# Performance work log

Hardware: AMD Instinct MI355X
Metric: run time of the kernel (lower is better)

Reference implementation:

```python
"""One inference step of a hybrid streaming encoder trunk (DEPTH layers), run for two request groups that share all weights.

Per layer (pre-RMSNorm, plain residual adds):
  x = x + 1/2 * SwiGLU_1(RMSNorm(x))                      # macaron half-step FFN
  h = RMSNorm(x); p = h @ w_in                            # single combined input projection
      p columns = [v | c_gate | b_gate | (short-conv mixer, D_CONV each)] [u (S5 mixer, D_SSM)] [g_conv | g_ssm (D_MODEL each)]
  y_conv = (b_gate * causal_dwconv3(c_gate * v)) @ w_conv_out          # -> D_MODEL
  y_ssm  = GLU(gelu(Re(C . s_t) + D * u)),  s_t = Abar s_{t-1} + Bbar u_t  # complex-diagonal S5, groups of 16 channels
  x = x + (sigmoid(g_conv) * y_conv + sigmoid(g_ssm) * y_ssm) @ w_o
  x = x + 1/2 * SwiGLU_2(RMSNorm(x))
final RMSNorm.

Inputs:
  x_prompt      (BATCH, SEQ, D_MODEL)          first frames of new streams (no history)
  x_sample      (DEC_BATCH, DEC_SEQ, D_MODEL)  next frames of running streams
  state_conv    (DEPTH, DEC_BATCH, CONV_WIDTH-1, D_CONV)   last 2 short-conv input rows
  state_ssm_re  (DEPTH, DEC_BATCH, N_GROUPS, STATE_DIM)    real part of S5 state
  state_ssm_im  (DEPTH, DEC_BATCH, N_GROUPS, STATE_DIM)    imaginary part of S5 state
  then the weights (leading DEPTH axis except norm_final).
Returns the tuple
  (y_prompt (BATCH, SEQ, D_MODEL), y_sample (DEC_BATCH, DEC_SEQ, D_MODEL),
   conv_prompt (DEPTH, BATCH, 2, D_CONV), ssm_re_prompt (DEPTH, BATCH, N_GROUPS, STATE_DIM), ssm_im_prompt (same),
   conv_sample (DEPTH, DEC_BATCH, 2, D_CONV), ssm_re_sample (DEPTH, DEC_BATCH, N_GROUPS, STATE_DIM), ssm_im_sample (same))
"""
import math
import jax, jax.numpy as jnp
from jax import lax

D_MODEL = 1024
BATCH = 4
SEQ = 4096
DEPTH = 1
DEC_BATCH = 32
DEC_SEQ = 32

D_CONV = 1024
CONV_WIDTH = 3
D_SSM = 1024
GROUP_SIZE = 16
N_GROUPS = D_SSM // GROUP_SIZE
STATE_DIM = 64
D_FF = 2816
N_IN = 3 * D_CONV + D_SSM + 2 * D_MODEL
RMS_EPS = 1e-6
DT_MIN = 1e-3
DT_MAX = 1e-1


def rms_norm(x, g):
    xf = x.astype(jnp.float32)
    y = xf * lax.rsqrt(jnp.mean(xf * xf, axis=-1, keepdims=True) + RMS_EPS)
    return (y * g.astype(jnp.float32)).astype(x.dtype)


def swiglu(h, wg, wu, wd):
    return (jax.nn.silu(h @ wg) * (h @ wu)) @ wd


def short_conv(z, prev, w):
    L = z.shape[1]
    zp = jnp.concatenate([prev.astype(z.dtype), z], axis=1)
    out = w[0] * zp[:, 0:L]
    for k in range(1, CONV_WIDTH):
        out = out + w[k] * zp[:, k:k + L]
    return out, zp[:, L:]


def s5_scan(u, h0, lam_re, lam_im, log_step, b_re, b_im, c_re, c_im, d_skip):
    f32 = jnp.float32
    bsz, L, _ = u.shape
    uf = u.astype(f32)
    ug = uf.reshape(bsz, L, N_GROUPS, GROUP_SIZE)
    lam = lax.complex(lam_re.astype(f32), lam_im.astype(f32))
    step = jnp.exp(log_step.astype(f32))[:, None]
    lam_bar = jnp.exp(lam * step)
    b_bar = ((lam_bar - 1.0) / lam)[..., None] * lax.complex(b_re.astype(f32), b_im.astype(f32))
    bu = lax.complex(jnp.einsum('gpc,blgc->blgp', jnp.real(b_bar), ug),
                     jnp.einsum('gpc,blgc->blgp', jnp.imag(b_bar), ug))
    a = jnp.broadcast_to(lam_bar, bu.shape)

    def combine(left, right):
        a1, b1 = left
        a2, b2 = right
        return a2 * a1, a2 * b1 + b2

    a_cum, h = lax.associative_scan(combine, (a, bu), axis=1)
    if h0 is not None:
        h = h + a_cum * lax.complex(h0[0].astype(f32), h0[1].astype(f32))[:, None]
    c = lax.complex(c_re.astype(f32), c_im.astype(f32))
    y = jnp.real(jnp.einsum('gcp,blgp->blgc', c, h)).reshape(bsz, L, D_SSM)
    y = y + d_skip.astype(f32) * uf
    h_last = h[:, -1]
    return y.astype(u.dtype), jnp.real(h_last).astype(u.dtype), jnp.imag(h_last).astype(u.dtype)


def mixer(h, conv_prev, h0, w_in, w_conv, w_conv_out, lam_re, lam_im, log_step,
          b_re, b_im, c_re, c_im, d_skip, w_glu, w_o):
    proj = h @ w_in
    v, c_gate, b_gate, u, g_conv, g_ssm = jnp.split(
        proj, [D_CONV, 2 * D_CONV, 3 * D_CONV, 3 * D_CONV + D_SSM, 3 * D_CONV + D_SSM + D_MODEL], axis=-1)
    conv_out, conv_state = short_conv(c_gate * v, conv_prev, w_conv)
    y_conv = (b_gate * conv_out) @ w_conv_out
    y_s, s_re, s_im = s5_scan(u, h0, lam_re, lam_im, log_step, b_re, b_im, c_re, c_im, d_skip)
    glu = jax.nn.gelu(y_s) @ w_glu
    y_ssm = glu[..., :D_MODEL] * jax.nn.sigmoid(glu[..., D_MODEL:])
    merged = jax.nn.sigmoid(g_conv) * y_conv + jax.nn.sigmoid(g_ssm) * y_ssm
    return merged @ w_o, conv_state, s_re, s_im


def trunk(x, conv_prev, ssm_re0, ssm_im0, params):
    (norm_ffn1, w_ffn1_gate, w_ffn1_up, w_ffn1_down, norm_mix, w_in, w_conv, w_conv_out,
     ssm_lambda_re, ssm_lambda_im, ssm_log_step, ssm_b_re, ssm_b_im, ssm_c_re, ssm_c_im, ssm_d,
     w_glu, w_o, norm_ffn2, w_ffn2_gate, w_ffn2_up, w_ffn2_down, norm_final) = params
    convs, res, ims = [], [], []
    for l in range(DEPTH):
        x = x + 0.5 * swiglu(rms_norm(x, norm_ffn1[l]), w_ffn1_gate[l], w_ffn1_up[l], w_ffn1_down[l])
        if conv_prev is None:
            prev = jnp.zeros((x.shape[0], CONV_WIDTH - 1, D_CONV), x.dtype)
            h0 = None
        else:
            prev = conv_prev[l]
            h0 = (ssm_re0[l], ssm_im0[l])
        mix, cs, sre, sim = mixer(rms_norm(x, norm_mix[l]), prev, h0, w_in[l], w_conv[l], w_conv_out[l],
                                  ssm_lambda_re[l], ssm_lambda_im[l], ssm_log_step[l], ssm_b_re[l], ssm_b_im[l],
                                  ssm_c_re[l], ssm_c_im[l], ssm_d[l], w_glu[l], w_o[l])
        x = x + mix
        x = x + 0.5 * swiglu(rms_norm(x, norm_ffn2[l]), w_ffn2_gate[l], w_ffn2_up[l], w_ffn2_down[l])
        convs.append(cs)
        res.append(sre)
        ims.append(sim)
    return rms_norm(x, norm_final), jnp.stack(convs), jnp.stack(res), jnp.stack(ims)


def setup_inputs(seed: int = 0) -> dict:
    key = jax.random.key(seed)
    k = jax.random.split(key, 32)
    f32 = jnp.float32

    def nrm(i, shape, scale):
        return jax.random.normal(k[i], shape, f32) * scale

    def gain(i, shape):
        return 1.0 + 0.01 * jax.random.normal(k[i], shape, f32)

    lam_im = jnp.broadcast_to(math.pi * jnp.arange(STATE_DIM, dtype=f32), (DEPTH, N_GROUPS, STATE_DIM))
    return {
        "x_prompt": nrm(0, (BATCH, SEQ, D_MODEL), 1.0),
        "x_sample": nrm(1, (DEC_BATCH, DEC_SEQ, D_MODEL), 1.0),
        "state_conv": nrm(2, (DEPTH, DEC_BATCH, CONV_WIDTH - 1, D_CONV), 1.0),
        "state_ssm_re": nrm(3, (DEPTH, DEC_BATCH, N_GROUPS, STATE_DIM), 0.1),
        "state_ssm_im": nrm(4, (DEPTH, DEC_BATCH, N_GROUPS, STATE_DIM), 0.1),
        "norm_ffn1": gain(5, (DEPTH, D_MODEL)),
        "w_ffn1_gate": nrm(6, (DEPTH, D_MODEL, D_FF), D_MODEL ** -0.5),
        "w_ffn1_up": nrm(7, (DEPTH, D_MODEL, D_FF), D_MODEL ** -0.5),
        "w_ffn1_down": nrm(8, (DEPTH, D_FF, D_MODEL), D_FF ** -0.5),
        "norm_mix": gain(9, (DEPTH, D_MODEL)),
        "w_in": nrm(10, (DEPTH, D_MODEL, N_IN), D_MODEL ** -0.5),
        "w_conv": nrm(11, (DEPTH, CONV_WIDTH, D_CONV), CONV_WIDTH ** -0.5),
        "w_conv_out": nrm(12, (DEPTH, D_CONV, D_MODEL), D_CONV ** -0.5),
        "ssm_lambda_re": -0.5 + nrm(13, (DEPTH, N_GROUPS, STATE_DIM), 0.01),
        "ssm_lambda_im": lam_im + nrm(14, (DEPTH, N_GROUPS, STATE_DIM), 0.01),
        "ssm_log_step": jax.random.uniform(k[15], (DEPTH, N_GROUPS), f32,
                                           minval=math.log(DT_MIN), maxval=math.log(DT_MAX)),
        "ssm_b_re": nrm(16, (DEPTH, N_GROUPS, STATE_DIM, GROUP_SIZE), (2 * GROUP_SIZE) ** -0.5),
        "ssm_b_im": nrm(17, (DEPTH, N_GROUPS, STATE_DIM, GROUP_SIZE), (2 * GROUP_SIZE) ** -0.5),
        "ssm_c_re": nrm(18, (DEPTH, N_GROUPS, GROUP_SIZE, STATE_DIM), STATE_DIM ** -0.5),
        "ssm_c_im": nrm(19, (DEPTH, N_GROUPS, GROUP_SIZE, STATE_DIM), STATE_DIM ** -0.5),
        "ssm_d": nrm(20, (DEPTH, D_SSM), 1.0),
        "w_glu": nrm(21, (DEPTH, D_SSM, 2 * D_MODEL), D_SSM ** -0.5),
        "w_o": nrm(22, (DEPTH, D_MODEL, D_MODEL), D_MODEL ** -0.5),
        "norm_ffn2": gain(23, (DEPTH, D_MODEL)),
        "w_ffn2_gate": nrm(24, (DEPTH, D_MODEL, D_FF), D_MODEL ** -0.5),
        "w_ffn2_up": nrm(25, (DEPTH, D_MODEL, D_FF), D_MODEL ** -0.5),
        "w_ffn2_down": nrm(26, (DEPTH, D_FF, D_MODEL), D_FF ** -0.5),
        "norm_final": gain(27, (D_MODEL,)),
    }


def reference(x_prompt, x_sample, state_conv, state_ssm_re, state_ssm_im,
              norm_ffn1, w_ffn1_gate, w_ffn1_up, w_ffn1_down, norm_mix, w_in, w_conv, w_conv_out,
              ssm_lambda_re, ssm_lambda_im, ssm_log_step, ssm_b_re, ssm_b_im, ssm_c_re, ssm_c_im, ssm_d,
              w_glu, w_o, norm_ffn2, w_ffn2_gate, w_ffn2_up, w_ffn2_down, norm_final):
    params = (norm_ffn1, w_ffn1_gate, w_ffn1_up, w_ffn1_down, norm_mix, w_in, w_conv, w_conv_out,
              ssm_lambda_re, ssm_lambda_im, ssm_log_step, ssm_b_re, ssm_b_im, ssm_c_re, ssm_c_im, ssm_d,
              w_glu, w_o, norm_ffn2, w_ffn2_gate, w_ffn2_up, w_ffn2_down, norm_final)
    y_prompt, conv_p, ssm_re_p, ssm_im_p = trunk(x_prompt, None, None, None, params)
    y_sample, conv_s, ssm_re_s, ssm_im_s = trunk(x_sample, state_conv, state_ssm_re, state_ssm_im, params)
    return (y_prompt, y_sample, conv_p, ssm_re_p, ssm_im_p, conv_s, ssm_re_s, ssm_im_s)
```

## Files before the change

### kernel.hip

```cpp
#include <hip/hip_runtime.h>
#include <cstdio>
#include <cstdint>

#ifndef NSPLIT
#define NSPLIT 8
#endif
#ifndef PG8_SP2
#define PG8_SP2 1
#endif
#ifndef DUP_CONV
#define DUP_CONV 0
#endif
#ifndef MK_N_LAUNCHES
#define MK_N_LAUNCHES 1
#endif

constexpr int MP = 16384, MS = 1024, M = MP + MS;
constexpr int D = 1024, FF = 2816, NIN = 6144, NG = 64, NP = 64;
constexpr int SEQ = 4096, DSEQ = 32, NB = 4, NDB = 32;
constexpr float RMS_EPS = 1e-6f;
constexpr size_t O_Y = 0, O_CONVP = (size_t)M * D, O_SREP = O_CONVP + 8192, O_SIMP = O_SREP + 16384, O_CONVS = O_SIMP + 16384, O_SRES = O_CONVS + 65536, O_SIMS = O_SRES + 131072;

#define GAS __attribute__((address_space(1)))
#define LAS __attribute__((address_space(3)))
typedef unsigned short bf16_t;
typedef short bf16x8 __attribute__((ext_vector_type(8)));
typedef float f32x4 __attribute__((ext_vector_type(4)));
typedef float f32x2 __attribute__((ext_vector_type(2)));
typedef unsigned u32x4 __attribute__((ext_vector_type(4)));
typedef unsigned u32x2 __attribute__((ext_vector_type(2)));

__device__ __forceinline__ unsigned cvt_pk_bf16(float lo, float hi) { unsigned r; asm volatile("v_cvt_pk_bf16_f32 %0, %1, %2" : "=v"(r) : "v"(lo), "v"(hi)); return r; }
__device__ __forceinline__ float bf_lo(unsigned w) { return __uint_as_float(w << 16); }
__device__ __forceinline__ float bf_hi(unsigned w) { return __uint_as_float(w & 0xffff0000u); }
__device__ __forceinline__ float sigmoid_f(float v) { return __builtin_amdgcn_rcpf(1.0f + __builtin_amdgcn_exp2f(-1.4426950409f * v)); }
__device__ __forceinline__ float silu_f(float v) { return v * sigmoid_f(v); }
__device__ __forceinline__ float gelu_tanh_f(float v) { return v * sigmoid_f(1.5957691216f * (v + 0.044715f * v * v * v)); }

__device__ __forceinline__ void st16_wt(void* p, u32x4 v) { asm volatile("global_store_dwordx4 %0, %1, off sc1\n\ts_nop 1" :: "v"(p), "v"(v) : "memory"); }
#ifdef WT_STORES
__device__ __forceinline__ void st16(void* p, u32x4 v) { asm volatile("global_store_dwordx4 %0, %1, off sc1\n\ts_nop 1" :: "v"(p), "v"(v) : "memory"); }
__device__ __forceinline__ void st8(void* p, u32x2 v) { asm volatile("global_store_dwordx2 %0, %1, off sc1\n\ts_nop 1" :: "v"(p), "v"(v) : "memory"); }
#else
__device__ __forceinline__ void st16(void* p, u32x4 v) { *(u32x4*)p = v; }
__device__ __forceinline__ void st8(void* p, u32x2 v) { *(u32x2*)p = v; }
#endif

__device__ __forceinline__ u32x2 pack_unorm8(const float (&o)[8]) {
    u32x2 w = {0u, 0u};
#pragma unroll
    for (int j = 0; j < 4; ++j) { w.x = __builtin_amdgcn_cvt_pk_u8_f32(fmaf(o[j], 255.0f, 0.5f), j, w.x); w.y = __builtin_amdgcn_cvt_pk_u8_f32(fmaf(o[4 + j], 255.0f, 0.5f), j, w.y); }
    return w;
}
__device__ __forceinline__ float unorm8(unsigned w, int j) { return (float)((w >> (8 * j)) & 0xffu) * (1.0f / 255.0f); }

constexpr int RING_BYTES = 131072;
constexpr int SCR_OFF = RING_BYTES;
constexpr int LDS_BYTES = 163840;
constexpr int LDSCTL_OFF = LDS_BYTES - 512;

namespace pg8 {
constexpr int BM = 256, BK = 64, HALF = 128, HTB = HALF * BK * 2, NXCD = 8, WGM = 8;
__host__ __device__ __forceinline__ int lds_byte(int r, int c) { const int st = (r >> 4) * 2 + (c >> 5), rr = r & 15, cc = c & 31, ob = rr * 64 + cc * 2; return st * 1024 + (ob ^ (((ob >> 9) & 1) << 5)); }
__host__ __device__ __forceinline__ void stage_rc(int b, int& R, int& C) { const int st = b / 1024, sb = b % 1024, swz = sb ^ (((sb >> 9) & 1) << 5); R = (st >> 1) * 16 + swz / 64; C = (st & 1) * 32 + (swz % 64) / 2; }
__host__ __device__ __forceinline__ int perm32(int rho) { const int n = rho >> 4, i = rho & 15; return 8 * (i >> 2) + 4 * n + (i & 3); }

struct Unit { int pm, pn, kt0, nkt, part, tidx; };
struct Gemm { const bf16_t* A; const bf16_t* Bt; int M, N, K; unsigned a_rs, a_gs; };

struct StaticOrder {
    int nM, nN, nwg, G, c, nkt, ns, q, r, mp;
    __host__ __device__ __forceinline__ void init(int M_, int N_, int K_, int G_, int c_, int ns_) { nM = M_ / BM; nN = N_ / BM; nwg = nM * nN; G = G_; c = c_; nkt = K_ / BK; ns = ns_; q = nwg / G; r = nwg - q * G; mp = nM; if (ns != 8 || r == 0 || r * ns > G || nkt < 16) ns = 1; }
    __host__ __device__ __forceinline__ bool init_tailpanels(int M_, int N_, int K_, int G_, int c_, int tp) { nM = M_ / BM; nN = N_ / BM; nwg = nM * nN; G = G_; c = c_; nkt = K_ / BK; ns = 8; mp = nM - tp;
        q = (mp * nN) / G; r = tp * nN; return (mp * nN == q * G) && (r * ns <= G) && nkt >= 16; }
    __host__ __device__ __forceinline__ void tile(int L, Unit& u) const {
        const int nm = mp, nw = mp * nN;
        if (L >= nw) { const int j = L - nw; u.pm = mp + j / nN; u.pn = j % nN; return; }
        int wgid = L; { const int qq = nw / NXCD, rr = nw % NXCD, xcd = wgid % NXCD, off = wgid / NXCD; wgid = (xcd < rr ? xcd * (qq + 1) : rr * (qq + 1) + (xcd - rr) * qq) + off; }
        const int nig = WGM * nN, gid = wgid / nig, fm = gid * WGM, gsz = (nm - fm) < WGM ? (nm - fm) : WGM;
        u.pm = fm + ((wgid % nig) % gsz); u.pn = (wgid % nig) / gsz;
    }
    __device__ __forceinline__ void after_unit(int, int) const {}
    __host__ __device__ __forceinline__ bool next(int i, Unit& u) const {
        u.kt0 = 0; u.nkt = nkt; u.part = -1; u.tidx = 0;
        if (ns > 1) {
            const bool has_tail = c < r * ns;
            if (has_tail && i == 0) { u.tidx = c / ns; u.part = c % ns; tile(q * G + u.tidx, u);
                const int pairs = nkt / 2, p0 = u.part * pairs / ns, p1 = (u.part + 1) * pairs / ns; u.kt0 = 2 * p0; u.nkt = 2 * (p1 - p0); return true; }
            const int j = has_tail ? i - 1 : i; if (j >= q) return false;
            tile(j * G + c, u); return true; }
        const long L = (long)i * G + c; if (L >= nwg) return false;
        tile((int)L, u); return true;
    }
};

constexpr int ZF_N1 = 12;
struct ZFirstOrder {
    StaticOrder A, B; int nA, nB, G, c, nkt, last_a; unsigned* done;
    __device__ __forceinline__ void init(int G_, int c_, unsigned* done_) { G = G_; c = c_; done = done_; A.init(M, ZF_N1 * BM, D, G_, c_, 1); B.init(M, (NIN / BM - ZF_N1) * BM, D, G_, c_, 1); nA = A.nwg; nB = B.nwg; nkt = D / BK;
        last_a = (c < nA) ? (nA - 1 - c) / G : -1; }
    __device__ __forceinline__ bool next(int i, Unit& u) const {
        u.kt0 = 0; u.nkt = nkt; u.part = -1; u.tidx = 0; const int L = i * G + c;
        if (L < nA) { A.tile(L, u); return true; }
        if (L < nA + nB) { B.tile(L - nA, u); u.pn += ZF_N1; return true; }
        return false;
    }
    __device__ __forceinline__ void after_unit(int ui, int tid) const {
        if (ui != last_a) return;
        asm volatile("s_waitcnt vmcnt(0)" ::: "memory"); __syncthreads();
        if (tid == 0) { __builtin_amdgcn_fence(__ATOMIC_RELEASE, "agent"); asm volatile("s_waitcnt vmcnt(0)" ::: "memory"); __hip_atomic_fetch_add(done, 1u, __ATOMIC_RELAXED, __HIP_MEMORY_SCOPE_AGENT); }
    }
    __device__ __forceinline__ int publishers() const { return nA < G ? nA : G; }
    __device__ __forceinline__ bool has_last_round_unit() const { return ((nA + nB - 1) / G) * G + c < nA + nB; }
};

typedef f32x4 Acc[2][2][4][2];

__device__ __forceinline__ float rrms_of(const float* ss, int row) { const f32x4 p = *(const f32x4*)(ss + (size_t)row * 4); return rsqrtf(((p[0] + p[1]) + (p[2] + p[3])) * (1.0f / D) + RMS_EPS); }

typedef f32x4 Slice[2][2];
struct EpiSwiGLU {
    static constexpr bool PERM = true, IDEM = true, RSCALE = true, FINAL = false; static constexpr int BATCH = 1;
    bf16_t* H; const float* ss;
    struct In {};
    __device__ __forceinline__ In load(const Unit&, int, int, int, int, int, int) const { return In{}; }
    __device__ __forceinline__ void rows(const Slice& v, const In&, const Unit& u, int ai, int m, int wr, int wc, int fr, int fq, LAS float* scr) const {
        const int rt = ai * HALF + wr * 64 + m * 16 + fr, row = u.pm * BM + rt, col0 = u.pn * HALF + wc * 32 + 8 * fq; const float s = scr[rt], s2 = s * s, sl = -1.4426950409f * s;
        float o[8];
#pragma unroll
        for (int n = 0; n < 2; ++n)
#pragma unroll
            for (int j = 0; j < 4; ++j) { const float gg = v[0][n][j]; o[n * 4 + j] = (gg * v[1][n][j]) * (s2 * __builtin_amdgcn_rcpf(1.0f + __builtin_amdgcn_exp2f(gg * sl))); }
        u32x4 w; w.x = cvt_pk_bf16(o[0], o[1]); w.y = cvt_pk_bf16(o[2], o[3]); w.z = cvt_pk_bf16(o[4], o[5]); w.w = cvt_pk_bf16(o[6], o[7]);
        st16(H + (size_t)row * FF + col0, w);
    }
    __device__ __forceinline__ void finish(const Unit&, LAS unsigned char*, int, int) const {}
};

template <bool BASE_BF16, bool OUT_F32, bool OUT_BF16>
struct EpiResid {
    static constexpr bool PERM = true, IDEM = true, RSCALE = false, FINAL = false; static constexpr int BATCH = 4;
    const float* base_p; const float* base_s; const bf16_t* base_b; float* out; bf16_t* xb; float* ss; float alpha;
    struct In { f32x4 b[2][2]; u32x4 w[2]; };
    __device__ __forceinline__ In load(const Unit& u, int ai, int m, int wr, int wc, int fr, int fq) const {
        const int row = u.pm * BM + ai * HALF + wr * 64 + m * 16 + fr, col0 = u.pn * BM + wc * 32 + 8 * fq; const size_t off = (size_t)row * D + col0;
        const float* base = (u.pm < MP / BM) ? base_p : (base_s - (size_t)MP * D); In in;
#pragma unroll
        for (int bj = 0; bj < 2; ++bj) {
            if (BASE_BF16) in.w[bj] = *(const u32x4*)(base_b + off + bj * HALF);
            else { in.b[bj][0] = *(const f32x4*)(base + off + bj * HALF); in.b[bj][1] = *(const f32x4*)(base + off + bj * HALF + 4); } }
        return in;
    }
    __device__ __forceinline__ void rows(const Slice& v, const In& in, const Unit& u, int ai, int m, int wr, int wc, int fr, int fq, LAS float* scr) const {
        const int rt = ai * HALF + wr * 64 + m * 16 + fr, row = u.pm * BM + rt, col0 = u.pn * BM + wc * 32 + 8 * fq;
        const size_t off = (size_t)row * D + col0; float sq = 0.f;
#pragma unroll
        for (int bj = 0; bj < 2; ++bj) { f32x4 b0, b1;
            if (BASE_BF16) { const u32x4 w = in.w[bj]; b0 = (f32x4){bf_lo(w.x), bf_hi(w.x), bf_lo(w.y), bf_hi(w.y)}; b1 = (f32x4){bf_lo(w.z), bf_hi(w.z), bf_lo(w.w), bf_hi(w.w)}; } else { b0 = in.b[bj][0]; b1 = in.b[bj][1]; }
            const f32x4 x0 = b0 + alpha * v[bj][0], x1 = b1 + alpha * v[bj][1];
            if (OUT_F32) { *(f32x4*)(out + off + bj * HALF) = x0; *(f32x4*)(out + off + bj * HALF + 4) = x1; }
            sq += ((x0[0] * x0[0] + x0[1] * x0[1]) + (x0[2] * x0[2] + x0[3] * x0[3])) + ((x1[0] * x1[0] + x1[1] * x1[1]) + (x1[2] * x1[2] + x1[3] * x1[3]));
            if (OUT_BF16) { u32x4 w; w.x = cvt_pk_bf16(x0[0], x0[1]); w.y = cvt_pk_bf16(x0[2], x0[3]); w.z = cvt_pk_bf16(x1[0], x1[1]); w.w = cvt_pk_bf16(x1[2], x1[3]); st16(xb + off + bj * HALF, w); } }
        sq += __shfl_xor(sq, 16); sq += __shfl_xor(sq, 32);
        if (fq == 0) scr[rt * 4 + wc] = sq;
    }
    __device__ __forceinline__ void finish(const Unit& u, LAS unsigned char* lds, int tid, int sel) const {
        LAS float* scr = (LAS float*)(lds + SCR_OFF);
        asm volatile("s_waitcnt lgkmcnt(0)" ::: "memory"); __builtin_amdgcn_s_barrier(); asm volatile("" ::: "memory");
        if (tid < 256 && (sel < 0 || (((tid >> 7) * 4 + ((tid >> 4) & 3)) == sel))) { const f32x4 p = *(const LAS f32x4*)(scr + tid * 4); ss[(size_t)(u.pm * BM + tid) * 4 + u.pn] = (p[0] + p[1]) + (p[2] + p[3]); }
    }
};

struct EpiMixIn {
    static constexpr bool PERM = true, IDEM = true, RSCALE = true, FINAL = false; static constexpr int BATCH = 1;
    bf16_t *Z, *BG, *U; unsigned char *SG8C, *SG8S; const float* ss; float* dout;
    struct In {};
    __device__ __forceinline__ In load(const Unit&, int, int, int, int, int, int) const { return In{}; }
    __device__ __forceinline__ void rows(const Slice& v, const In&, const Unit& u, int ai, int m, int wr, int wc, int fr, int fq, LAS float* scr) const {
        const int rt = ai * HALF + wr * 64 + m * 16 + fr, row = u.pm * BM + rt; const int pn = u.pn; const float s = scr[rt];
        if (pn < 8) {
            const int col = pn * HALF + wc * 32 + 8 * fq; float o[8];
#pragma unroll
            for (int n = 0; n < 2; ++n)
#pragma unroll
                for (int j = 0; j < 4; ++j) o[n * 4 + j] = (s * v[0][n][j]) * (s * v[1][n][j]);
            u32x4 w; w.x = cvt_pk_bf16(o[0], o[1]); w.y = cvt_pk_bf16(o[2], o[3]); w.z = cvt_pk_bf16(o[4], o[5]); w.w = cvt_pk_bf16(o[6], o[7]);
            st16(Z + (size_t)row * D + col, w);
            int t, seq; float* cs;
            if (row < MP) { seq = row >> 12; t = (row & 4095) - (SEQ - 2); cs = dout + O_CONVP; } else { const int r2 = row - MP; seq = r2 >> 5; t = (r2 & 31) - (DSEQ - 2); cs = dout + O_CONVS; }
            if (t >= 0) { float* p = cs + ((size_t)seq * 2 + t) * D + col; *(f32x4*)p = (f32x4){o[0], o[1], o[2], o[3]}; *(f32x4*)(p + 4) = (f32x4){o[4], o[5], o[6], o[7]}; }
        } else {
#pragma unroll
            for (int bj = 0; bj < 2; ++bj) { const int cc = (pn & 3) * BM + bj * HALF + wc * 32 + 8 * fq; float o[8];
#pragma unroll
                for (int n = 0; n < 2; ++n)
#pragma unroll
                    for (int j = 0; j < 4; ++j) { const float x = s * v[bj][n][j]; o[n * 4 + j] = (pn >= 16) ? sigmoid_f(x) : x; }
                if (pn >= 16) { const u32x2 g8 = pack_unorm8(o); st8((pn < 20 ? SG8C : SG8S) + (size_t)row * D + cc, g8); }
                else { u32x4 w; w.x = cvt_pk_bf16(o[0], o[1]); w.y = cvt_pk_bf16(o[2], o[3]); w.z = cvt_pk_bf16(o[4], o[5]); w.w = cvt_pk_bf16(o[6], o[7]);
                    if (pn < 12) st16(BG + (size_t)row * D + cc, w);
                    else st16(U + ((size_t)(cc >> 4) * M + row) * 16 + (cc & 15), w); } }
        }
    }
    __device__ __forceinline__ void finish(const Unit&, LAS unsigned char*, int, int) const {}
};

struct EpiConvOut {
    static constexpr bool PERM = true, IDEM = true, RSCALE = false, FINAL = false; static constexpr int BATCH = 8;
    const unsigned char* G8; bf16_t* T;
    struct In { u32x2 g[2]; };
    __device__ __forceinline__ In load(const Unit& u, int ai, int m, int wr, int wc, int fr, int fq) const {
        const int row = u.pm * BM + ai * HALF + wr * 64 + m * 16 + fr, col0 = u.pn * BM + wc * 32 + 8 * fq; In in;
#pragma unroll
        for (int bj = 0; bj < 2; ++bj) in.g[bj] = *(const u32x2*)(G8 + (size_t)row * D + col0 + bj * HALF);
        return in;
    }
    __device__ __forceinline__ void rows(const Slice& v, const In& in, const Unit& u, int ai, int m, int wr, int wc, int fr, int fq, LAS float*) const {
        const int row = u.pm * BM + ai * HALF + wr * 64 + m * 16 + fr, col0 = u.pn * BM + wc * 32 + 8 * fq;
#pragma unroll
        for (int bj = 0; bj < 2; ++bj) { const u32x2 g = in.g[bj]; u32x4 w;
            w.x = cvt_pk_bf16(unorm8(g.x, 0) * v[bj][0][0], unorm8(g.x, 1) * v[bj][0][1]); w.y = cvt_pk_bf16(unorm8(g.x, 2) * v[bj][0][2], unorm8(g.x, 3) * v[bj][0][3]);
            w.z = cvt_pk_bf16(unorm8(g.y, 0) * v[bj][1][0], unorm8(g.y, 1) * v[bj][1][1]); w.w = cvt_pk_bf16(unorm8(g.y, 2) * v[bj][1][2], unorm8(g.y, 3) * v[bj][1][3]);
            st16(T + (size_t)row * D + col0 + bj * HALF, w); }
    }
    __device__ __forceinline__ void finish(const Unit&, LAS unsigned char*, int, int) const {}
};

struct EpiGlu {
    static constexpr bool PERM = true, IDEM = true, RSCALE = false, FINAL = false; static constexpr int BATCH = 8;
    const bf16_t* T0; const unsigned char* SG8; bf16_t* MG;
    struct In { u32x4 t; u32x2 g; };
    __device__ __forceinline__ In load(const Unit& u, int ai, int m, int wr, int wc, int fr, int fq) const {
        const int row = u.pm * BM + ai * HALF + wr * 64 + m * 16 + fr, col0 = u.pn * HALF + wc * 32 + 8 * fq; const size_t off = (size_t)row * D + col0;
        In in; in.t = *(const u32x4*)(T0 + off); in.g = *(const u32x2*)(SG8 + off); return in;
    }
    __device__ __forceinline__ void rows(const Slice& v, const In& in, const Unit& u, int ai, int m, int wr, int wc, int fr, int fq, LAS float*) const {
        const int row = u.pm * BM + ai * HALF + wr * 64 + m * 16 + fr, col0 = u.pn * HALF + wc * 32 + 8 * fq; const size_t off = (size_t)row * D + col0;
        const u32x4 t = in.t; const u32x2 g = in.g; float o[8];
        const float tv[8] = {bf_lo(t.x), bf_hi(t.x), bf_lo(t.y), bf_hi(t.y), bf_lo(t.z), bf_hi(t.z), bf_lo(t.w), bf_hi(t.w)};
        const float gv[8] = {unorm8(g.x, 0), unorm8(g.x, 1), unorm8(g.x, 2), unorm8(g.x, 3), unorm8(g.y, 0), unorm8(g.y, 1), unorm8(g.y, 2), unorm8(g.y, 3)};
#pragma unroll
        for (int n = 0; n < 2; ++n)
#pragma unroll
            for (int j = 0; j < 4; ++j) o[n * 4 + j] = tv[n * 4 + j] + gv[n * 4 + j] * v[0][n][j] * sigmoid_f(v[1][n][j]);
        u32x4 w; w.x = cvt_pk_bf16(o[0], o[1]); w.y = cvt_pk_bf16(o[2], o[3]); w.z = cvt_pk_bf16(o[4], o[5]); w.w = cvt_pk_bf16(o[6], o[7]);
        st16(MG + off, w);
    }
    __device__ __forceinline__ void finish(const Unit&, LAS unsigned char*, int, int) const {}
};

struct EpiFinal {
    static constexpr bool PERM = true, IDEM = false, RSCALE = false, FINAL = true;
    const bf16_t* base_b; float* Y; float* xs; unsigned* cnt; unsigned* cnt2; const float* g; float alpha;
    struct In { u32x4 w[2]; };
    struct Gv { f32x4 g[2][2]; };
    __device__ __forceinline__ In load(const Unit& u, int ai, int m, int wr, int wc, int fr, int fq) const {
        const int row = u.pm * BM + ai * HALF + wr * 64 + m * 16 + fr, col0 = u.pn * BM + wc * 32 + 8 * fq; const size_t off = (size_t)row * D + col0; In in;
#pragma unroll
        for (int bj = 0; bj < 2; ++bj) in.w[bj] = *(const u32x4*)(base_b + off + bj * HALF);
        return in;
    }
    __device__ __forceinline__ Gv load_g(const Unit& u, int wc, int fq) const { const int col0 = u.pn * BM + wc * 32 + 8 * fq; Gv r;
#pragma unroll
        for (int bj = 0; bj < 2; ++bj)
#pragma unroll
            for (int n = 0; n < 2; ++n) r.g[bj][n] = *(const f32x4*)(g + col0 + bj * HALF + n * 4);
        return r; }
    __device__ __forceinline__ void pass1(Slice& v, const In& in, const Unit& u, int ai, int m, int wr, int wc, int fr, int fq, LAS float* scr) const {
        const int rt = ai * HALF + wr * 64 + m * 16 + fr; float sq = 0.f;
#pragma unroll
        for (int bj = 0; bj < 2; ++bj) { const u32x4 w = in.w[bj];
#pragma unroll
            for (int n = 0; n < 2; ++n) { const unsigned w0 = n ? w.z : w.x, w1 = n ? w.w : w.y; const f32x4 b = {bf_lo(w0), bf_hi(w0), bf_lo(w1), bf_hi(w1)};
                const f32x4 x = b + alpha * v[bj][n]; v[bj][n] = x; sq += (x[0] * x[0] + x[1] * x[1]) + (x[2] * x[2] + x[3] * x[3]); } }
        sq += __shfl_xor(sq, 16); sq += __shfl_xor(sq, 32);
        if (fq == 0) scr[rt * 4 + wc] = sq;
    }
    __device__ __forceinline__ void exchange(const Unit& u, int sel, LAS unsigned char* lds, int tid) const {
        LAS float* scr = (LAS float*)(lds + SCR_OFF); const int wid = __builtin_amdgcn_readfirstlane(tid >> 6), lane = tid & 63;
        const bool mine = tid < 256 && (sel < 0 || (((tid >> 7) * 4 + ((tid >> 4) & 3)) == sel));
        unsigned* c = sel < 0 ? cnt + 64 * u.pm : cnt2 + 64 * ((u.pm - MP / BM) * 8 + sel);
        asm volatile("s_waitcnt lgkmcnt(0)" ::: "memory"); __builtin_amdgcn_s_barrier(); asm volatile("" ::: "memory");
        if (mine) { const f32x4 p = *(const LAS f32x4*)(scr + tid * 4); __hip_atomic_store((unsigned*)(xs + (size_t)(u.pm * BM + tid) * 4 + u.pn), __float_as_uint((p[0] + p[1]) + (p[2] + p[3])), __ATOMIC_RELAXED, __HIP_MEMORY_SCOPE_AGENT); }
        asm volatile("s_waitcnt vmcnt(0)" ::: "memory");
        if (lane == 0) __hip_atomic_fetch_add(c, 1u, __ATOMIC_RELAXED, __HIP_MEMORY_SCOPE_AGENT);
        if (wid == 0) { unsigned sp = 0; while ((unsigned)__builtin_amdgcn_readfirstlane(__hip_atomic_load(c, __ATOMIC_RELAXED, __HIP_MEMORY_SCOPE_AGENT)) < 32u) { __builtin_amdgcn_s_sleep(2); if (++sp > (1u << 22)) break; }
            __builtin_amdgcn_fence(__ATOMIC_ACQUIRE, "agent"); }
        asm volatile("s_waitcnt vmcnt(0) lgkmcnt(0)" ::: "memory"); __builtin_amdgcn_s_barrier(); asm volatile("" ::: "memory");
        if (mine) { const unsigned* sl = (const unsigned*)(xs + (size_t)(u.pm * BM + tid) * 4); float t = 0.f;
#pragma unroll
            for (int k = 0; k < 4; ++k) t += __uint_as_float(__hip_atomic_load(sl + k, __ATOMIC_RELAXED, __HIP_MEMORY_SCOPE_AGENT));
            scr[1024 + tid] = rsqrtf(t * (1.0f / D) + RMS_EPS); }
        asm volatile("s_waitcnt lgkmcnt(0)" ::: "memory"); __builtin_amdgcn_s_barrier(); asm volatile("" ::: "memory");
    }
    __device__ __forceinline__ void pass2(const Slice& v, const Gv& gv, const Unit& u, int ai, int m, int wr, int wc, int fr, int fq, const LAS float* scr) const {
        const int rt = ai * HALF + wr * 64 + m * 16 + fr, row = u.pm * BM + rt, col0 = u.pn * BM + wc * 32 + 8 * fq; const size_t off = (size_t)row * D + col0; const float s = scr[1024 + rt];
#pragma unroll
        for (int bj = 0; bj < 2; ++bj)
#pragma unroll
            for (int n = 0; n < 2; ++n) *(f32x4*)(Y + off + bj * HALF + n * 4) = v[bj][n] * s * gv.g[bj][n];
    }
};

template <class Epi>
__device__ __forceinline__ void run_epilogue(const Epi& E, const Acc& acc, const Unit& u, int wr, int wc, int fr, int fq, LAS unsigned char* lds, int tid, int par, bool has_next, int next_pm) {
    LAS float* scr = (LAS float*)(lds + SCR_OFF);
    LAS float* tab = scr + 1024 + par * 256;
    f32x4 nx = {1.f, 1.f, 1.f, 1.f};
    if constexpr (Epi::RSCALE) { if (has_next) nx = *(const f32x4*)(E.ss + (size_t)(next_pm * BM + (tid & 255)) * 4); }
    constexpr int NB = Epi::BATCH;
#pragma unroll
    for (int k0 = 0; k0 < 8; k0 += NB) { typename Epi::In in[NB];
#pragma unroll
        for (int k = 0; k < NB; ++k) in[k] = E.load(u, (k0 + k) >> 2, (k0 + k) & 3, wr, wc, fr, fq);
#pragma unroll
        for (int k = 0; k < NB; ++k) { const int ai = (k0 + k) >> 2, m = (k0 + k) & 3;
            const Slice v = {{acc[ai][0][m][0], acc[ai][0][m][1]}, {acc[ai][1][m][0], acc[ai][1][m][1]}}; E.rows(v, in[k], u, ai, m, wr, wc, fr, fq, Epi::RSCALE ? tab : scr); } }
    if (Epi::RSCALE && has_next) scr[1024 + (par ^ 1) * 256 + (tid & 255)] = rsqrtf(((nx[0] + nx[1]) + (nx[2] + nx[3])) * (1.0f / D) + RMS_EPS);
    E.finish(u, lds, tid, -1);
}
__device__ __forceinline__ void store_partial(u32x2* P, int ns, const Acc& acc, const Unit& u, int tid) {
    u32x2* p = P + ((size_t)(u.tidx * ns + u.part) * 32) * 512 + tid;
#pragma unroll
    for (int ai = 0; ai < 2; ++ai)
#pragma unroll
        for (int bj = 0; bj < 2; ++bj)
#pragma unroll
            for (int m = 0; m < 4; ++m)
#pragma unroll
                for (int n = 0; n < 2; ++n) { const f32x4 v = acc[ai][bj][m][n]; u32x2 w; w.x = cvt_pk_bf16(v[0], v[1]); w.y = cvt_pk_bf16(v[2], v[3]);
                    asm volatile("global_store_dwordx2 %0, %1, off sc1\n\ts_nop 1" :: "v"(&p[(size_t)((((ai * 2 + bj) * 4 + m) * 2 + n)) * 512]), "v"(w) : "memory"); }
}
template <bool SPLIT, class Epi, class Ord>
__device__ __forceinline__ void gemm_phase(LAS unsigned char* lds, const Gemm g, const Ord& S, const Epi& E, u32x2* P, unsigned* cnt) {
    const int tid = threadIdx.x, wid = __builtin_amdgcn_readfirstlane(tid >> 6), lane = tid & 63, wr = wid >> 2, wc = wid & 3, fr = lane & 15, fq = lane >> 4;
    const int K = g.K;
    unsigned voffA[2], voffB[2];
#pragma unroll
    for (int i = 0; i < 2; ++i) { int R, C; stage_rc(tid * 16 + i * 8192, R, C); const int Rb = Epi::PERM ? ((R & ~31) + perm32(R & 31)) : R;
        voffA[i] = (unsigned)R * g.a_rs + (unsigned)(C >> 4) * g.a_gs + (unsigned)(C & 15) * 2u; voffB[i] = (unsigned)(Rb * K + C) * 2u; }
    const size_t kstepA = (size_t)4 * g.a_gs, hstepA = (size_t)HALF * g.a_rs, tstepA = 2 * hstepA;
    const size_t kstepB = (size_t)(BK * 2), hstepB = (size_t)HALF * K * 2, tstepB = 2 * hstepB;
    const unsigned ldsw = (unsigned)wid * 1024u;
    const int aoff = lds_byte(wr * 64 + fr, fq * 8), boff = lds_byte(wc * 32 + fr, fq * 8);
#define PG8_SA(b, h) (((b) * 2 + (h)) * HTB)
#define PG8_SB(b, h) ((4 + (b) * 2 + (h)) * HTB)
#define PG8_STAGE(bufoff, gbase, voff) do { _Pragma("unroll") for (int _i = 0; _i < 2; ++_i) \
        __builtin_amdgcn_global_load_lds((const unsigned*)((const char*)(gbase) + (voff)[_i]), (LAS unsigned*)(lds + (bufoff) + ldsw + _i * 8192), 16, 0, 0); } while (0)
#define PG8_LDA(dst, b, h) do { _Pragma("unroll") for (int m = 0; m < 4; ++m) _Pragma("unroll") for (int k = 0; k < 2; ++k) dst[m][k] = *(const LAS bf16x8*)(lds + PG8_SA(b, h) + aoff + m * 2048 + k * 1024); } while (0)
#define PG8_LDB(dst, b, h) do { _Pragma("unroll") for (int n = 0; n < 2; ++n) _Pragma("unroll") for (int k = 0; k < 2; ++k) dst[n][k] = *(const LAS bf16x8*)(lds + PG8_SB(b, h) + boff + n * 2048 + k * 1024); } while (0)
#define PG8_MMA(ai, bj, At, Bt) do { __builtin_amdgcn_s_setprio(1); _Pragma("unroll") for (int m = 0; m < 4; ++m) _Pragma("unroll") for (int n = 0; n < 2; ++n) _Pragma("unroll") for (int k = 0; k < 2; ++k) \
        acc[ai][bj][m][n] = __builtin_amdgcn_mfma_f32_16x16x32_bf16(Bt[n][k], At[m][k], acc[ai][bj][m][n], 0, 0, 0); __builtin_amdgcn_s_setprio(0); } while (0)
#define PG8_WAIT_V(n) asm volatile("s_waitcnt vmcnt(" #n ")" ::: "memory")
#define PG8_WAIT_L(n) asm volatile("s_waitcnt lgkmcnt(" #n ")" ::: "memory")
#define PG8_BAR __builtin_amdgcn_s_barrier()
#define PG8_SCHED __builtin_amdgcn_sched_barrier(0)
    Unit cur, nxt; int ui = 0;
    if (!S.next(0, cur)) return;
    Acc acc;
#pragma unroll
    for (int a = 0; a < 2; ++a)
#pragma unroll
        for (int b = 0; b < 2; ++b)
#pragma unroll
            for (int m = 0; m < 4; ++m)
#pragma unroll
                for (int n = 0; n < 2; ++n) acc[a][b][m][n] = (f32x4){0.f, 0.f, 0.f, 0.f};
    bf16x8 At[4][2], B0[2][2], B1[2][2];
    if constexpr (Epi::RSCALE) { if (tid < 256) ((LAS float*)(lds + SCR_OFF))[1024 + tid] = rrms_of(E.ss, cur.pm * BM + tid); }
    const char* cA = (const char*)g.A + (size_t)cur.pm * tstepA + (size_t)cur.kt0 * kstepA; const char* cB = (const char*)g.Bt + (size_t)cur.pn * tstepB + (size_t)cur.kt0 * kstepB;
#if PG8_SP2
    PG8_STAGE(PG8_SB(0, 0), cB, voffB); PG8_STAGE(PG8_SB(0, 1), cB + hstepB, voffB); PG8_STAGE(PG8_SA(0, 0), cA, voffA); PG8_STAGE(PG8_SA(0, 1), cA + hstepA, voffA);
    if (wr == 1) PG8_BAR;
    PG8_WAIT_V(2); PG8_BAR;
    PG8_STAGE(PG8_SB(1, 0), cB + kstepB, voffB); PG8_STAGE(PG8_SA(1, 0), cA + kstepA, voffA); PG8_STAGE(PG8_SB(1, 1), cB + hstepB + kstepB, voffB);
    PG8_WAIT_V(6); PG8_BAR;
#else
    PG8_STAGE(PG8_SB(0, 0), cB, voffB); PG8_STAGE(PG8_SA(0, 0), cA, voffA); PG8_STAGE(PG8_SB(0, 1), cB + hstepB, voffB); PG8_STAGE(PG8_SA(0, 1), cA + hstepA, voffA);
    if (wr == 1) PG8_BAR;
    PG8_WAIT_V(4); PG8_BAR;
    PG8_STAGE(PG8_SB(1, 0), cB + kstepB, voffB); PG8_STAGE(PG8_SA(1, 0), cA + kstepA, voffA); PG8_STAGE(PG8_SB(1, 1), cB + hstepB + kstepB, voffB);
    PG8_WAIT_V(6); PG8_BAR;
#endif
    for (;;) {
#ifdef KDUP
        const bool has_next = S.next((ui + 1) >> 1, nxt); const bool do_epi = (ui & 1) != 0;
#else
        const bool has_next = S.next(ui + 1, nxt); const bool do_epi = true;
#endif
        const char* nA = has_next ? (const char*)g.A + (size_t)nxt.pm * tstepA + (size_t)nxt.kt0 * kstepA : cA; const char* nB = has_next ? (const char*)g.Bt + (size_t)nxt.pn * tstepB + (size_t)nxt.kt0 * kstepB : cB;
        const int nt = cur.nkt;
        for (int t = 0; t < nt; t += 2) {
            const bool last = (t == nt - 2);
            const char* a1 = cA + (size_t)(t + 1) * kstepA;
            const char* a2 = last ? nA : cA + (size_t)(t + 2) * kstepA; const char* b2 = last ? nB : cB + (size_t)(t + 2) * kstepB;
            const char* a3 = a2 + kstepA; const char* b3 = b2 + kstepB;
#if PG8_SP2
            PG8_LDB(B0, 0, 0); PG8_LDB(B1, 0, 1); PG8_SCHED; PG8_LDA(At, 0, 0); PG8_STAGE(PG8_SA(1, 1), a1 + hstepA, voffA);
            PG8_WAIT_V(8); PG8_WAIT_L(0); PG8_BAR; PG8_MMA(0, 0, At, B0); PG8_MMA(0, 1, At, B1); PG8_BAR; PG8_SCHED;
            PG8_LDA(At, 0, 1); PG8_STAGE(PG8_SB(0, 0), b2, voffB); PG8_STAGE(PG8_SB(0, 1), b2 + hstepB, voffB); PG8_STAGE(PG8_SA(0, 0), a2, voffA);
            PG8_WAIT_V(8); PG8_WAIT_L(0); PG8_BAR; PG8_MMA(1, 0, At, B0); PG8_MMA(1, 1, At, B1); PG8_BAR; PG8_SCHED;
            PG8_LDB(B0, 1, 0); PG8_LDB(B1, 1, 1); PG8_SCHED; PG8_LDA(At, 1, 0); PG8_STAGE(PG8_SA(0, 1), a2 + hstepA, voffA);
            PG8_WAIT_V(8); PG8_WAIT_L(0); PG8_BAR; PG8_MMA(0, 0, At, B0); PG8_MMA(0, 1, At, B1); PG8_BAR; PG8_SCHED;
            PG8_LDA(At, 1, 1); PG8_STAGE(PG8_SB(1, 0), b3, voffB); PG8_STAGE(PG8_SB(1, 1), b3 + hstepB, voffB); PG8_STAGE(PG8_SA(1, 0), a3, voffA);
            PG8_WAIT_V(8); PG8_WAIT_L(0); PG8_BAR; PG8_MMA(1, 0, At, B0); PG8_MMA(1, 1, At, B1); PG8_BAR; PG8_SCHED;
#else
            PG8_LDB(B0, 0, 0); PG8_SCHED; PG8_LDA(At, 0, 0); PG8_STAGE(PG8_SA(1, 1), a1 + hstepA, voffA);
            PG8_WAIT_L(8); PG8_BAR; PG8_WAIT_L(0); PG8_MMA(0, 0, At, B0); PG8_BAR; PG8_SCHED;
            PG8_LDB(B1, 0, 1); PG8_STAGE(PG8_SB(0, 0), b2, voffB);
            PG8_BAR; PG8_WAIT_L(0); PG8_MMA(0, 1, At, B1); PG8_BAR;
            PG8_LDA(At, 0, 1); PG8_STAGE(PG8_SA(0, 0), a2, voffA);
            PG8_BAR; PG8_WAIT_L(0); PG8_MMA(1, 0, At, B0); PG8_BAR; PG8_SCHED;
            PG8_STAGE(PG8_SB(0, 1), b2 + hstepB, voffB);
            PG8_WAIT_V(6); PG8_BAR; PG8_MMA(1, 1, At, B1); PG8_BAR;
            PG8_LDB(B0, 1, 0); PG8_SCHED; PG8_LDA(At, 1, 0); PG8_STAGE(PG8_SA(0, 1), a2 + hstepA, voffA);
            PG8_WAIT_L(8); PG8_BAR; PG8_WAIT_L(0); PG8_MMA(0, 0, At, B0); PG8_BAR; PG8_SCHED;
            PG8_LDB(B1, 1, 1); PG8_STAGE(PG8_SB(1, 0), b3, voffB);
            PG8_BAR; PG8_WAIT_L(0); PG8_MMA(0, 1, At, B1); PG8_BAR;
            PG8_LDA(At, 1, 1); PG8_STAGE(PG8_SA(1, 0), a3, voffA);
            PG8_BAR; PG8_WAIT_L(0); PG8_MMA(1, 0, At, B0); PG8_BAR; PG8_SCHED;
            PG8_STAGE(PG8_SB(1, 1), b3 + hstepB, voffB);
            PG8_WAIT_V(6); PG8_BAR; PG8_MMA(1, 1, At, B1); PG8_BAR;
#endif
        }
        if (wr == 0) PG8_BAR;
#ifdef KDUP
        if (do_epi) { _Pragma("unroll") for (int a_ = 0; a_ < 2; ++a_) _Pragma("unroll") for (int b_ = 0; b_ < 2; ++b_) _Pragma("unroll") for (int m_ = 0; m_ < 4; ++m_) _Pragma("unroll") for (int n_ = 0; n_ < 2; ++n_) acc[a_][b_][m_][n_] *= 0.5f; }
#endif
        if (!do_epi) {}
#ifdef EDUP
        else if (!SPLIT || cur.part < 0) { static_assert(!Epi::FINAL, "EDUP probe predates the fused final epilogue"); run_epilogue(E, acc, cur, wr, wc, fr, fq, lds, tid, ui & 1, false, 0); if (Epi::IDEM) { asm volatile("" ::: "memory"); run_epilogue(E, acc, cur, wr, wc, fr, fq, lds, tid, ui & 1, has_next, nxt.pm); } }
#else
        else if (!SPLIT || cur.part < 0) {
            if constexpr (Epi::FINAL) { LAS float* scr = (LAS float*)(lds + SCR_OFF);
                { typename Epi::In in[8];
#pragma unroll
                  for (int k = 0; k < 8; ++k) in[k] = E.load(cur, k >> 2, k & 3, wr, wc, fr, fq);
#pragma unroll
                  for (int k = 0; k < 8; ++k) { const int ai = k >> 2, m = k & 3; Slice v = {{acc[ai][0][m][0], acc[ai][0][m][1]}, {acc[ai][1][m][0], acc[ai][1][m][1]}}; E.pass1(v, in[k], cur, ai, m, wr, wc, fr, fq, scr);
                      acc[ai][0][m][0] = v[0][0]; acc[ai][0][m][1] = v[0][1]; acc[ai][1][m][0] = v[1][0]; acc[ai][1][m][1] = v[1][1]; } }
                const typename Epi::Gv gv = E.load_g(cur, wc, fq);
                E.exchange(cur, -1, lds, tid);
#pragma unroll
                for (int ai = 0; ai < 2; ++ai)
#pragma unroll
                    for (int m = 0; m < 4; ++m) { const Slice v = {{acc[ai][0][m][0], acc[ai][0][m][1]}, {acc[ai][1][m][0], acc[ai][1][m][1]}}; E.pass2(v, gv, cur, ai, m, wr, wc, fr, fq, scr); }
            } else run_epilogue(E, acc, cur, wr, wc, fr, fq, lds, tid, ui & 1, has_next, nxt.pm);
            S.after_unit(ui, tid);
        }
#endif
        else {
            store_partial(P, 8, acc, cur, tid);
            asm volatile("s_waitcnt vmcnt(0)" ::: "memory"); __syncthreads();
            if (tid == 0) { unsigned* c = cnt + 64 * cur.tidx;
                __hip_atomic_fetch_add(c, 1u, __ATOMIC_RELAXED, __HIP_MEMORY_SCOPE_AGENT);
                unsigned sp = 0; while (__hip_atomic_load(c, __ATOMIC_RELAXED, __HIP_MEMORY_SCOPE_AGENT) < 8u) { __builtin_amdgcn_s_sleep(1); if (++sp > (1u << 22)) break; } }
            __syncthreads();
            const int sel = cur.part, sai = sel >> 2, sm = sel & 3; LAS float* scr = (LAS float*)(lds + SCR_OFF);
            Slice v = {{{0.f, 0.f, 0.f, 0.f}, {0.f, 0.f, 0.f, 0.f}}, {{0.f, 0.f, 0.f, 0.f}, {0.f, 0.f, 0.f, 0.f}}};
            { u32x2 t[8][2][2];
#pragma unroll
              for (int pp = 0; pp < 8; ++pp) { const u32x2* p = P + ((size_t)(cur.tidx * 8 + pp) * 32) * 512 + tid;
#pragma unroll
                  for (int bj = 0; bj < 2; ++bj)
#pragma unroll
                      for (int n = 0; n < 2; ++n) { const unsigned long long q8 = __hip_atomic_load((const unsigned long long*)&p[(size_t)((((sai * 2 + bj) * 4 + sm) * 2 + n)) * 512], __ATOMIC_RELAXED, __HIP_MEMORY_SCOPE_AGENT);
                          t[pp][bj][n] = (u32x2){(unsigned)q8, (unsigned)(q8 >> 32)}; } }
#pragma unroll
              for (int pp = 0; pp < 8; ++pp)
#pragma unroll
                  for (int bj = 0; bj < 2; ++bj)
#pragma unroll
                      for (int n = 0; n < 2; ++n) { const u32x2 w = t[pp][bj][n]; v[bj][n] += (f32x4){bf_lo(w.x), bf_hi(w.x), bf_lo(w.y), bf_hi(w.y)}; } }
            Unit fu = cur; fu.part = -1;
            if constexpr (Epi::FINAL) { const typename Epi::In fin = E.load(fu, sai, sm, wr, wc, fr, fq); const typename Epi::Gv gv = E.load_g(fu, wc, fq); E.pass1(v, fin, fu, sai, sm, wr, wc, fr, fq, scr); E.exchange(fu, sel, lds, tid); E.pass2(v, gv, fu, sai, sm, wr, wc, fr, fq, scr); }
            else { const typename Epi::In fin = E.load(fu, sai, sm, wr, wc, fr, fq); E.rows(v, fin, fu, sai, sm, wr, wc, fr, fq, scr); E.finish(fu, lds, tid, sel); }
        }
        if (!has_next) break;
        if (do_epi) {
#pragma unroll
        for (int a = 0; a < 2; ++a)
#pragma unroll
            for (int b = 0; b < 2; ++b)
#pragma unroll
                for (int m = 0; m < 4; ++m)
#pragma unroll
                    for (int n = 0; n < 2; ++n) acc[a][b][m][n] = (f32x4){0.f, 0.f, 0.f, 0.f};
        }
        cur = nxt; cA = nA; cB = nB; ++ui;
        if (wr == 1) PG8_BAR;
    }
    PG8_WAIT_V(0);
    PG8_BAR;
#undef PG8_SA
#undef PG8_SB
#undef PG8_STAGE
#undef PG8_LDA
#undef PG8_LDB
#undef PG8_MMA
#undef PG8_WAIT_V
#undef PG8_WAIT_L
#undef PG8_BAR
#undef PG8_SCHED
}
}

constexpr size_t MiB = 1u << 20;
constexpr size_t WS_CTL = 0, CTL_ZERO_BYTES = 128 * 1024;
constexpr size_t WS_SS = 1 * MiB;
constexpr size_t SS_BYTES = (size_t)M * 4 * 4;
constexpr size_t WS_W1T = 3 * MiB, WS_W3T = 7 * MiB, WS_TOEP = 11 * MiB, WS_LAM = 12 * MiB;
constexpr size_t WS_WGU = 13 * MiB;
constexpr size_t WS_WD = 24 * MiB;
constexpr size_t WS_WIN = WS_WD + (size_t)D * FF * 2;
constexpr size_t WS_WCO = WS_WIN + (size_t)NIN * D * 2;
constexpr size_t WS_WGLU = WS_WCO + (size_t)D * D * 2;
constexpr size_t WS_WO = WS_WGLU + (size_t)2 * D * D * 2;
constexpr size_t WS_XA = 50 * MiB;
constexpr size_t SLOT = (size_t)M * D * 2;
constexpr size_t WS_R = 84 * MiB;
constexpr size_t WS_END = WS_R + 5 * SLOT;
static_assert(WS_WO + (size_t)D * D * 2 <= WS_XA && WS_XA + SLOT <= WS_R && WS_END <= 256 * MiB && (size_t)M * FF * 2 <= 4 * SLOT, "d_ws map");
constexpr int CW_BAR = 1024;
constexpr int CW_FIN = 16384;
constexpr int CW_ZF = 4992;
constexpr int CW_CNT = 5120;

#define XB_TMO      128
#define XB_XCNT(j)  (256  + 64 * (j))
#define XB_XSUB(j)  (1280 + 64 * (j))
#define XB_XGEN(j)  (2304 + 64 * (j))
#define XB_TOP      3328
#define XB_TOPGEN   3392
#define XCD_BAR_WORDS 3456
#define XB_SPIN_CAP (1u << 20)
__device__ __forceinline__ unsigned xb_ld(unsigned* p)              { return __hip_atomic_load(p, __ATOMIC_RELAXED, __HIP_MEMORY_SCOPE_AGENT); }
__device__ __forceinline__ unsigned xb_add(unsigned* p, unsigned v) { return __hip_atomic_fetch_add(p, v, __ATOMIC_RELAXED, __HIP_MEMORY_SCOPE_AGENT); }
__device__ __forceinline__ unsigned xb_xcc_id() { return (unsigned)__builtin_amdgcn_s_getreg((3 << 11) | 20) & 0xFu; }
#define XB_SPIN(cond, bar) do { unsigned _sp = 0; while (cond) { __builtin_amdgcn_s_sleep(1); \
    if ((++_sp & 255u) == 0u) { if (xb_ld(&(bar)[XB_TMO])) break; if (_sp > XB_SPIN_CAP) { atomicAdd(&(bar)[XB_TMO], 1u); break; } } } } while (0)
struct XcdBarrier { unsigned* bar; unsigned x; volatile LAS unsigned* st; };
__device__ __forceinline__ XcdBarrier xcd_barrier_post(unsigned* bar, volatile LAS unsigned* st) {
    XcdBarrier b; b.bar = bar; b.x = xb_xcc_id(); b.st = st;
    if (threadIdx.x == 0) (void)xb_add(&bar[XB_XCNT(b.x)], 1u);
    return b;
}
__device__ __forceinline__ void xcd_barrier_complete(unsigned* bar, unsigned x, unsigned& nloc, unsigned& nx) {
    const unsigned G = gridDim.x * gridDim.y * gridDim.z;
    unsigned sum, cnt, mine, sp = 0u;
    for (;;) {
        sum = 0u; cnt = 0u; mine = 0u;
#pragma unroll
        for (unsigned j = 0; j < 16; ++j) { const unsigned c = xb_ld(&bar[XB_XCNT(j)]); sum += c; cnt += (c > 0u) ? 1u : 0u; mine = (j == x) ? c : mine; }
        if (sum == G) break;
        __builtin_amdgcn_s_sleep(1);
        if ((++sp & 255u) == 0u) { if (xb_ld(&bar[XB_TMO])) break; if (sp > XB_SPIN_CAP) { atomicAdd(&bar[XB_TMO], 1u); break; } }
    }
    nloc = mine > 0u ? mine : 1u; nx = cnt > 0u ? cnt : 1u;
}
__device__ __forceinline__ void xcd_barrier(const XcdBarrier& b) {
    asm volatile("s_waitcnt vmcnt(0)" ::: "memory");
    __syncthreads();
    if (threadIdx.x == 0) {
        unsigned* bar = b.bar;
        __builtin_amdgcn_s_waitcnt(0);
        unsigned nloc = b.st[0], nx = b.st[1];
        if (nloc == 0u) { xcd_barrier_complete(bar, b.x, nloc, nx); b.st[0] = nloc; b.st[1] = nx; }
        const unsigned old = xb_add(&bar[XB_XSUB(b.x)], 1u);
        const unsigned gen = old / nloc;
        if (old + 1u == (gen + 1u) * nloc) {
            __builtin_amdgcn_fence(__ATOMIC_RELEASE, "agent");
            asm volatile("s_waitcnt vmcnt(0)" ::: "memory");
            const unsigned og = xb_add(&bar[XB_TOP], 1u);
            const unsigned tg = og / nx;
            if (og + 1u == (tg + 1u) * nx) xb_add(&bar[XB_TOPGEN], 1u);
            else XB_SPIN(xb_ld(&bar[XB_TOPGEN]) == tg, bar);
            __builtin_amdgcn_fence(__ATOMIC_ACQUIRE, "agent");
            xb_add(&bar[XB_XGEN(b.x)], 1u);
            asm volatile("s_waitcnt vmcnt(0)" ::: "memory");
        } else {
            XB_SPIN(xb_ld(&bar[XB_XGEN(b.x)]) == gen, bar);
            __builtin_amdgcn_fence(__ATOMIC_ACQUIRE, "agent");
            asm volatile("s_waitcnt vmcnt(0)" ::: "memory");
        }
    }
    __syncthreads();
}

struct Args {
    const float* in[28]; float* out; unsigned char* ws; int ph_lo, ph_hi;
};
#define LDS_WAIT() asm volatile("s_waitcnt lgkmcnt(0)" ::: "memory")

__device__ __forceinline__ float wave_sum(float v) {
#pragma unroll
    for (int o = 1; o < 64; o <<= 1) v += __shfl_xor(v, o);
    return v;
}

__device__ __forceinline__ void transpose_item(const float* W, int N, bf16_t* WT, int K, int drow0, const float* gain, LAS float* scr, int k0, int n0, int lane) {
    const int l15 = lane & 15, q = lane >> 4;
    f32x4 v[16];
#pragma unroll
    for (int i = 0; i < 16; ++i) v[i] = *(const f32x4*)(W + (size_t)(k0 + 4 * i + q) * N + n0 + 4 * l15);
#pragma unroll
    for (int i = 0; i < 16; ++i) { const int kk = 4 * i + q; const float gsc = gain ? gain[k0 + kk] : 1.0f; LAS float* d = scr + kk * 65 + 4 * l15;
        d[0] = v[i][0] * gsc; d[1] = v[i][1] * gsc; d[2] = v[i][2] * gsc; d[3] = v[i][3] * gsc; }
    LDS_WAIT(); asm volatile("" ::: "memory");
    const int c = lane & 7;
#pragma unroll
    for (int j = 0; j < 8; ++j) { const int n = (lane >> 3) + 8 * j; const LAS float* sp = scr + (8 * c) * 65 + n;
        u32x4 o; o.x = cvt_pk_bf16(sp[0 * 65], sp[1 * 65]); o.y = cvt_pk_bf16(sp[2 * 65], sp[3 * 65]); o.z = cvt_pk_bf16(sp[4 * 65], sp[5 * 65]); o.w = cvt_pk_bf16(sp[6 * 65], sp[7 * 65]);
        *(u32x4*)(WT + (size_t)(drow0 + n) * K + k0 + 8 * c) = o; }
    LDS_WAIT(); asm volatile("" ::: "memory");
}
__device__ __forceinline__ int pair_lo(int n) { return 256 * (n >> 7) + (n & 127); }
__device__ __forceinline__ int pair_hi(int n) { return 256 * (n >> 7) + 128 + (n & 127); }
constexpr int IT_GU = (D / 64) * (FF / 64), IT_DN = (FF / 64) * (D / 64), IT_FFN = 2 * IT_GU + IT_DN;
__device__ __forceinline__ void conv_ffn_item(int r, const float* wg, const float* wu, const float* wd, const float* gain, bf16_t* WGU, bf16_t* WDt, LAS float* scr, int lane) {
    if (r < IT_GU) { const int kb = r / (FF / 64), nb = r % (FF / 64); transpose_item(wg, FF, WGU, D, pair_lo(64 * nb), gain, scr, 64 * kb, 64 * nb, lane); return; } r -= IT_GU;
    if (r < IT_GU) { const int kb = r / (FF / 64), nb = r % (FF / 64); transpose_item(wu, FF, WGU, D, pair_hi(64 * nb), gain, scr, 64 * kb, 64 * nb, lane); return; } r -= IT_GU;
    { const int kb = r / (D / 64), nb = r % (D / 64); transpose_item(wd, D, WDt, FF, 64 * nb, nullptr, scr, 64 * kb, 64 * nb, lane); }
}

constexpr int IT_WIN = (D / 64) * (NIN / 64), IT_CO = (D / 64) * (D / 64), IT_GLU = (D / 64) * (2 * D / 64), IT_O = IT_CO;
constexpr int ITB_FFN2 = IT_FFN, ITB_WIN = 2 * IT_FFN, ITB_CO = ITB_WIN + IT_WIN, ITB_GLU = ITB_CO + IT_CO, ITB_O = ITB_GLU + IT_GLU, ITB_END = ITB_O + IT_O;
__device__ __forceinline__ void conv_range(const Args& a, LAS unsigned char* lds, int lo, int hi, int idx, int n, int wave, int lane) {
    unsigned char* ws = a.ws; LAS float* scr = (LAS float*)(lds + wave * 16896);
    bf16_t* WGU = (bf16_t*)(ws + WS_WGU); bf16_t* WDt = (bf16_t*)(ws + WS_WD); bf16_t* WIN = (bf16_t*)(ws + WS_WIN); bf16_t* WCO = (bf16_t*)(ws + WS_WCO); bf16_t* WGLU = (bf16_t*)(ws + WS_WGLU); bf16_t* WOt = (bf16_t*)(ws + WS_WO);
    bf16_t* WGU1 = (bf16_t*)a.out; bf16_t* WD1 = WGU1 + (size_t)2 * FF * D;
    for (int it = lo + idx; it < hi; it += n) {
        int r = it;
        if (r < IT_FFN) { conv_ffn_item(r, a.in[6], a.in[7], a.in[8], a.in[5], WGU1, WD1, scr, lane); continue; } r -= IT_FFN;
        if (r < IT_FFN) { conv_ffn_item(r, a.in[24], a.in[25], a.in[26], a.in[23], WGU, WDt, scr, lane); continue; } r -= IT_FFN;
        if (r < IT_WIN) { const int kb = r / (NIN / 64), nb = r % (NIN / 64), n0 = 64 * nb; const int dr = n0 < 1024 ? pair_lo(n0) : (n0 < 2048 ? pair_hi(n0 - 1024) : n0);
            transpose_item(a.in[10], NIN, WIN, D, dr, a.in[9], scr, 64 * kb, n0, lane); continue; } r -= IT_WIN;
        if (r < IT_CO) { const int kb = r / (D / 64), nb = r % (D / 64); transpose_item(a.in[12], D, WCO, D, 64 * nb, nullptr, scr, 64 * kb, 64 * nb, lane); continue; } r -= IT_CO;
        if (r < IT_GLU) { const int kb = r / (2 * D / 64), nb = r % (2 * D / 64), n0 = 64 * nb; const int dr = n0 < 1024 ? pair_lo(n0) : pair_hi(n0 - 1024);
            transpose_item(a.in[21], 2 * D, WGLU, D, dr, nullptr, scr, 64 * kb, n0, lane); continue; } r -= IT_GLU;
        { const int kb = r / (D / 64), nb = r % (D / 64); transpose_item(a.in[22], D, WOt, D, 64 * nb, nullptr, scr, 64 * kb, 64 * nb, lane); }
    }
}

typedef float cplx __attribute__((ext_vector_type(2)));
#define CX(a, b) ((cplx){(a), (b)})
__device__ __forceinline__ cplx cmul(cplx a, cplx b) { return CX(a.x * b.x - a.y * b.y, a.x * b.y + a.y * b.x); }
__device__ __forceinline__ cplx cfma(cplx a, cplx b, cplx c) { return CX(fmaf(a.x, b.x, fmaf(-a.y, b.y, c.x)), fmaf(a.x, b.y, fmaf(a.y, b.x, c.y))); }

__device__ __forceinline__ void ssm_tables_job(const Args& a, LAS unsigned char* lds, int g, int part, int tid) {
    LAS cplx* pw = (LAS cplx*)lds;
    LAS cplx* bb = pw + 17 * 64;
    LAS cplx* cc = bb + 64 * 16;
    LAS float* kt = (LAS float*)(cc + 16 * 64);
    const float* lam_re = a.in[13] + g * NP; const float* lam_im = a.in[14] + g * NP; const float stepv = expf(a.in[15][g]);
    const float* b_re = a.in[16] + (size_t)g * NP * 16; const float* b_im = a.in[17] + (size_t)g * NP * 16;
    const float* c_re = a.in[18] + (size_t)g * 16 * NP; const float* c_im = a.in[19] + (size_t)g * 16 * NP; const float* dsk = a.in[20] + g * 16;
    unsigned char* ws = a.ws;
    for (int idx = tid; idx < 17 * 64; idx += 512) { const int tau = idx >> 6, p = idx & 63;
        const float zr = (float)tau * stepv * lam_re[p]; const double zt = (double)tau * (double)stepv * (double)lam_im[p] * 0.15915494309189535;
        const float rt = (float)(zt - rint(zt));
        const float mag = __builtin_amdgcn_exp2f(zr * 1.4426950409f); pw[idx] = CX(mag * __builtin_amdgcn_cosf(rt), mag * __builtin_amdgcn_sinf(rt)); }
    for (int idx = tid; idx < 64 * 16; idx += 512) { const int p = idx >> 4;
        const float lr = lam_re[p], li = lam_im[p], zr = stepv * lr; const double zt = (double)stepv * (double)li * 0.15915494309189535; const float rt = (float)(zt - rint(zt));
        const float ex1 = zr * (1.0f + zr * (0.5f + zr * (0.16666667f + zr * (0.041666668f + zr * 0.0083333338f))));
        const float sn = __builtin_amdgcn_sinf(rt), cs = __builtin_amdgcn_cosf(rt), sh = __builtin_amdgcn_sinf(0.5f * rt);
        const float nr = ex1 * cs - 2.0f * sh * sh, ni = (ex1 + 1.0f) * sn;
        const float den = 1.0f / (lr * lr + li * li); const cplx q = CX((nr * lr + ni * li) * den, (ni * lr - nr * li) * den);
        bb[idx] = cmul(q, CX(b_re[idx], b_im[idx])); }
    for (int idx = tid; idx < 16 * 64; idx += 512) cc[idx] = CX(c_re[idx], c_im[idx]);
    __syncthreads();
    {
        bf16_t* W1T = (bf16_t*)(ws + WS_W1T) + (size_t)g * 32768;
        for (int o8 = part * 1024 + tid; o8 < part * 1024 + 1024; o8 += 512) { const int lane = o8 & 63, nt = (o8 >> 6) & 7, ks = o8 >> 9; const int n = nt * 16 + (lane & 15), p = n & 63, isim = n >> 6; float v[8];
#pragma unroll
            for (int jj = 0; jj < 8; ++jj) { const int kk = ks * 32 + 8 * (lane >> 4) + jj, j = kk >> 4, c1 = kk & 15; const cplx pr = cmul(pw[(15 - j) * 64 + p], bb[p * 16 + c1]); v[jj] = isim ? pr.y : pr.x; }
            u32x4 w; w.x = cvt_pk_bf16(v[0], v[1]); w.y = cvt_pk_bf16(v[2], v[3]); w.z = cvt_pk_bf16(v[4], v[5]); w.w = cvt_pk_bf16(v[6], v[7]);
            *(u32x4*)(W1T + (size_t)o8 * 8) = w; }
        bf16_t* W3T = (bf16_t*)(ws + WS_W3T) + (size_t)g * 32768;
        for (int o8 = part * 1024 + tid; o8 < part * 1024 + 1024; o8 += 512) { const int lane = o8 & 63, i = (o8 >> 6) & 15, ks = o8 >> 10; const int c = lane & 15; float v[8];
#pragma unroll
            for (int jj = 0; jj < 8; ++jj) { const int k = ks * 32 + 8 * (lane >> 4) + jj, p = k & 63, isim = k >> 6; const cplx cl = cmul(cc[c * 64 + p], pw[(i + 1) * 64 + p]); v[jj] = isim ? -cl.y : cl.x; }
            u32x4 w; w.x = cvt_pk_bf16(v[0], v[1]); w.y = cvt_pk_bf16(v[2], v[3]); w.z = cvt_pk_bf16(v[4], v[5]); w.w = cvt_pk_bf16(v[6], v[7]);
            *(u32x4*)(W3T + (size_t)o8 * 8) = w; }
        float* KT = (float*)(ws + WS_TOEP) + (size_t)g * 4096;
        for (int idx = part * 1024 + tid; idx < part * 1024 + 1024; idx += 512) { const int tau = idx >> 8, c = (idx >> 4) & 15, c1 = idx & 15; float sa = 0.f, sb = 0.f;
#pragma unroll 8
            for (int p = 0; p < 64; p += 2) { const cplx t0 = cmul(cc[c * 64 + p], pw[tau * 64 + p]), b0 = bb[p * 16 + c1], t1 = cmul(cc[c * 64 + p + 1], pw[tau * 64 + p + 1]), b1 = bb[(p + 1) * 16 + c1];
                sa += t0.x * b0.x - t0.y * b0.y; sb += t1.x * b1.x - t1.y * b1.y; }
            float sv = sa + sb; if (tau == 0 && c == c1) sv += dsk[c];
            KT[idx] = sv; }
        if (part == 0 && tid < 64) ((cplx*)(ws + WS_LAM))[g * 64 + tid] = pw[16 * 64 + tid];
    }
    __syncthreads();
}

constexpr int L_US = 0, L_SL = 67584, L_SIN = 101376, L_TOEP = 118784, L_ASEG = 135168, L_CARRY = 139264;
struct SsmFrags { bf16x8 w1[8]; bf16x8 w3[2][4]; cplx lam; };
#define LBAR() do { asm volatile("s_waitcnt lgkmcnt(0)" ::: "memory"); __builtin_amdgcn_s_barrier(); asm volatile("" ::: "memory"); } while (0)
template <bool SAMPLE>
__device__ __forceinline__ void ssm_tile(const Args& a, LAS unsigned char* lds, int g, int row0, int tile, bool first, bool last, int seq, const SsmFrags& F, bool has_next_tile, int tid, bf16_t* Yg) {
    const int wid = __builtin_amdgcn_readfirstlane(tid >> 6), lane = tid & 63, l15 = lane & 15, q = lane >> 4;
    unsigned char* ws = a.ws;
    bf16_t* Ug = (bf16_t*)(ws + WS_R + 2 * SLOT) + ((size_t)g * M + row0) * 16;
    const int ub = L_US + (tile & 1) * 33792, ubn = L_US + ((tile + 1) & 1) * 33792;
    u32x4 pf[4];
    if (has_next_tile) {
#pragma unroll
        for (int k = 0; k < 4; ++k) pf[k] = ((const u32x4*)(Ug + 16384))[tid + 512 * k]; }
#pragma unroll
    for (int rb = 0; rb < 4; ++rb) { f32x4 acc = {0.f, 0.f, 0.f, 0.f};
#pragma unroll
        for (int ks = 0; ks < 8; ++ks) { const bf16x8 av = *(const LAS bf16x8*)(lds + ub + (rb * 16 + l15) * 528 + ks * 64 + q * 16); acc = __builtin_amdgcn_mfma_f32_16x16x32_bf16(F.w1[ks], av, acc, 0, 0, 0); }
        *(LAS f32x4*)(lds + L_SL + ((rb * 16 + l15) * 132 + wid * 16 + q * 4) * 4) = acc; }
    LBAR();
    {
        const int p = lane, seg = wid; const LAS float* Sl = (const LAS float*)(lds + L_SL); LAS bf16_t* Sin = (LAS bf16_t*)(lds + L_SIN);
        const cplx L1 = F.lam;
        if (!SAMPLE) {
            LAS cplx* Aseg = (LAS cplx*)(lds + L_ASEG); LAS cplx* carry = (LAS cplx*)(lds + L_CARRY);
            cplx sv[8];
#pragma unroll
            for (int c = 0; c < 8; ++c) { const int ch = seg * 8 + c; sv[c] = CX(Sl[ch * 132 + p], Sl[ch * 132 + 64 + p]); }
            cplx acc = CX(0.f, 0.f);
#pragma unroll
            for (int c = 0; c < 8; ++c) acc = cfma(L1, acc, sv[c]);
            Aseg[seg * 64 + p] = acc;
            LBAR();
            const cplx L2 = cmul(L1, L1), L4 = cmul(L2, L2), L8 = cmul(L4, L4);
            cplx x = first ? CX(0.f, 0.f) : carry[(tile & 1) * 64 + p];
            for (int s = 0; s < seg; ++s) x = cfma(L8, x, Aseg[s * 64 + p]);
#pragma unroll
            for (int c = 0; c < 8; ++c) { const int ch = seg * 8 + c; Sin[ch * 136 + p] = (bf16_t)(cvt_pk_bf16(x.x, 0.f) & 0xffffu); Sin[ch * 136 + 64 + p] = (bf16_t)(cvt_pk_bf16(x.y, 0.f) & 0xffffu);
                x = cfma(L1, x, sv[c]); }
            if (seg == 7) { carry[((tile + 1) & 1) * 64 + p] = x;
                if (last) { a.out[O_SREP + ((size_t)seq * NG + g) * NP + p] = x.x; a.out[O_SIMP + ((size_t)seq * NG + g) * NP + p] = x.y; } }
        } else {
#pragma unroll
            for (int sq = 0; sq < 4; ++sq) { const int s = seg * 4 + sq; const size_t so = ((size_t)s * NG + g) * NP + p;
                cplx x = CX(a.in[3][so], a.in[4][so]);
#pragma unroll
                for (int c = 0; c < 2; ++c) { const int ch = 2 * s + c; Sin[ch * 136 + p] = (bf16_t)(cvt_pk_bf16(x.x, 0.f) & 0xffffu); Sin[ch * 136 + 64 + p] = (bf16_t)(cvt_pk_bf16(x.y, 0.f) & 0xffffu);
                    x = cfma(L1, x, CX(Sl[ch * 132 + p], Sl[ch * 132 + 64 + p])); }
                a.out[O_SRES + so] = x.x; a.out[O_SIMS + so] = x.y; }
        }
    }
    LBAR();
    {
        f32x4 acc[2][4];
#pragma unroll
        for (int t2 = 0; t2 < 2; ++t2)
#pragma unroll
            for (int rb = 0; rb < 4; ++rb) acc[t2][rb] = (f32x4){0.f, 0.f, 0.f, 0.f};
#pragma unroll
        for (int ks = 0; ks < 4; ++ks)
#pragma unroll
            for (int rb = 0; rb < 4; ++rb) { const bf16x8 av = *(const LAS bf16x8*)(lds + L_SIN + (rb * 16 + l15) * 272 + ks * 64 + q * 16);
                acc[0][rb] = __builtin_amdgcn_mfma_f32_16x16x32_bf16(F.w3[0][ks], av, acc[0][rb], 0, 0, 0); acc[1][rb] = __builtin_amdgcn_mfma_f32_16x16x32_bf16(F.w3[1][ks], av, acc[1][rb], 0, 0, 0); }
#pragma unroll
        for (int t2 = 0; t2 < 2; ++t2) { const int i = t2 ? 15 - wid : wid; const int ns = (i >> 1) + 1;
            bf16x8 bfc = *(const LAS bf16x8*)(lds + L_TOEP + (i * 64 + lane) * 16); bf16x8 avc[4];
#pragma unroll
            for (int rb = 0; rb < 4; ++rb) avc[rb] = *(const LAS bf16x8*)(lds + ub + (rb * 16 + l15) * 528 + q * 16);
            for (int s2 = 0; s2 < ns; ++s2) { const int sn = (s2 + 1 < ns) ? s2 + 1 : s2;
                const bf16x8 bfn = *(const LAS bf16x8*)(lds + L_TOEP + ((i - 2 * sn) * 64 + lane) * 16); bf16x8 avn[4];
#pragma unroll
                for (int rb = 0; rb < 4; ++rb) avn[rb] = *(const LAS bf16x8*)(lds + ub + (rb * 16 + l15) * 528 + sn * 64 + q * 16);
#pragma unroll
                for (int rb = 0; rb < 4; ++rb) acc[t2][rb] = __builtin_amdgcn_mfma_f32_16x16x32_bf16(bfc, avc[rb], acc[t2][rb], 0, 0, 0);
                bfc = bfn;
#pragma unroll
                for (int rb = 0; rb < 4; ++rb) avc[rb] = avn[rb]; }
#pragma unroll
            for (int rb = 0; rb < 4; ++rb) { u32x2 w; w.x = cvt_pk_bf16(gelu_tanh_f(acc[t2][rb][0]), gelu_tanh_f(acc[t2][rb][1])); w.y = cvt_pk_bf16(gelu_tanh_f(acc[t2][rb][2]), gelu_tanh_f(acc[t2][rb][3]));
                *(LAS u32x2*)(lds + L_SL + (rb * 16 + l15) * 528 + i * 32 + q * 8) = w; } }
    }
    LBAR();
#pragma unroll
    for (int k = 0; k < 4; ++k) { const int i = tid + 512 * k; const u32x4 v = *(const LAS u32x4*)(lds + L_SL + (i >> 5) * 528 + (i & 31) * 16); ((u32x4*)Yg)[i] = v; }
    if (has_next_tile) {
#pragma unroll
        for (int k = 0; k < 4; ++k) { const int i = tid + 512 * k; *(LAS u32x4*)(lds + ubn + (i >> 5) * 528 + (i & 31) * 16) = pf[k]; } }
    LBAR();
}
__device__ __forceinline__ void ssm_item_begin(const Args& a, LAS unsigned char* lds, int g, int row0, SsmFrags& F, int tid) {
    const int wid = __builtin_amdgcn_readfirstlane(tid >> 6), lane = tid & 63;
    unsigned char* ws = a.ws;
    const bf16_t* W1T = (const bf16_t*)(ws + WS_W1T) + (size_t)g * 32768; const bf16_t* W3T = (const bf16_t*)(ws + WS_W3T) + (size_t)g * 32768;
    const bf16_t* Ug = (const bf16_t*)(ws + WS_R + 2 * SLOT) + ((size_t)g * M + row0) * 16;
    u32x4 uv[4]; f32x4 ka[2][2];
#pragma unroll
    for (int k = 0; k < 4; ++k) uv[k] = ((const u32x4*)Ug)[tid + 512 * k];
    const float* KT = (const float*)(ws + WS_TOEP) + (size_t)g * 4096;
#pragma unroll
    for (int k = 0; k < 2; ++k) { const int o8 = tid + 512 * k, ln = o8 & 63, d = o8 >> 6, qq = ln >> 4, dd = d - (qq >> 1); const float* src = KT + (dd < 0 ? 0 : dd) * 256 + (ln & 15) * 16 + 8 * (qq & 1);
        ka[k][0] = *(const f32x4*)src; ka[k][1] = *(const f32x4*)(src + 4); if (dd < 0) { ka[k][0] = (f32x4){0.f, 0.f, 0.f, 0.f}; ka[k][1] = (f32x4){0.f, 0.f, 0.f, 0.f}; } }
#pragma unroll
    for (int ks = 0; ks < 8; ++ks) F.w1[ks] = *(const bf16x8*)(W1T + ((size_t)(ks * 8 + wid) * 64 + lane) * 8);
#pragma unroll
    for (int t2 = 0; t2 < 2; ++t2) { const int i = t2 ? 15 - wid : wid;
#pragma unroll
        for (int ks = 0; ks < 4; ++ks) F.w3[t2][ks] = *(const bf16x8*)(W3T + ((size_t)(ks * 16 + i) * 64 + lane) * 8); }
    F.lam = ((const cplx*)(ws + WS_LAM))[g * 64 + lane];
#pragma unroll
    for (int k = 0; k < 4; ++k) { const int i = tid + 512 * k; *(LAS u32x4*)(lds + L_US + (i >> 5) * 528 + (i & 31) * 16) = uv[k]; }
#pragma unroll
    for (int k = 0; k < 2; ++k) { u32x4 w; w.x = cvt_pk_bf16(ka[k][0][0], ka[k][0][1]); w.y = cvt_pk_bf16(ka[k][0][2], ka[k][0][3]); w.z = cvt_pk_bf16(ka[k][1][0], ka[k][1][1]); w.w = cvt_pk_bf16(ka[k][1][2], ka[k][1][3]);
        *(LAS u32x4*)(lds + L_TOEP + (tid + 512 * k) * 16) = w; }
    LDS_WAIT(); __syncthreads();
}

typedef float f32x8 __attribute__((ext_vector_type(8)));
__device__ __forceinline__ f32x8 bf8_to_f32(u32x4 v) { return (f32x8){bf_lo(v.x), bf_hi(v.x), bf_lo(v.y), bf_hi(v.y), bf_lo(v.z), bf_hi(v.z), bf_lo(v.w), bf_hi(v.w)}; }
__device__ __forceinline__ f32x8 ld_f32x8(const float* p) { const f32x4 a = *(const f32x4*)p, b = *(const f32x4*)(p + 4); return (f32x8){a[0], a[1], a[2], a[3], b[0], b[1], b[2], b[3]}; }
template <int NR>
__device__ __forceinline__ void conv_rows(const float* cstate, const bf16_t* Z, const bf16_t* BG, bf16_t* ZC, int r0, int c0, f32x8 w0, f32x8 w1, f32x8 w2, f32x8& z1, f32x8& z2) {
    u32x4 zv[NR], bv[NR];
#pragma unroll
    for (int rr = 0; rr < NR; ++rr) { zv[rr] = *(const u32x4*)(Z + (size_t)(r0 + rr) * D + c0); bv[rr] = *(const u32x4*)(BG + (size_t)(r0 + rr) * D + c0); }
#pragma unroll
    for (int rr = 0; rr < NR; ++rr) { const int row = r0 + rr;
        const bool st = (row < MP) ? ((row & 4095) == 0) : (((row - MP) & 31) == 0);
        if (st) { if (row < MP) { z1 = (f32x8)(0.f); z2 = (f32x8)(0.f); }
            else { const int s = (row - MP) >> 5; const float* pv = cstate + (size_t)s * 2 * D + c0; z2 = ld_f32x8(pv); z1 = ld_f32x8(pv + D); } }
        const f32x8 z0 = bf8_to_f32(zv[rr]), b0 = bf8_to_f32(bv[rr]);
        const f32x8 o = b0 * (w0 * z2 + w1 * z1 + w2 * z0); z2 = z1; z1 = z0;
        u32x4 w; w.x = cvt_pk_bf16(o[0], o[1]); w.y = cvt_pk_bf16(o[2], o[3]); w.z = cvt_pk_bf16(o[4], o[5]); w.w = cvt_pk_bf16(o[6], o[7]);
        *(u32x4*)(ZC + (size_t)row * D + c0) = w; }
}

constexpr int NPHASE = 10;
__global__ void __launch_bounds__(512, 2) mk_fwd(Args a) {
    extern __shared__ __attribute__((aligned(16))) unsigned char lds_raw[];
    LAS unsigned char* lds = (LAS unsigned char*)lds_raw;
    const int tid = threadIdx.x, lane = tid & 63, wave = __builtin_amdgcn_readfirstlane(tid >> 6);
    const int G = gridDim.x; const int bx = blockIdx.x; const int vcu = (G % 8 == 0) ? (bx % 8) * (G / 8) + bx / 8 : bx;
    unsigned char* ws = a.ws;
    volatile LAS unsigned* MISC = (volatile LAS unsigned*)(lds + LDSCTL_OFF);
    if (tid < 64) MISC[tid] = 0u;
    __syncthreads();
    XcdBarrier bar; bar.bar = (unsigned*)(ws + WS_CTL) + CW_BAR; bar.x = 0; bar.st = nullptr;
    const int lo = a.ph_lo, hi = a.ph_hi;
    if (hi - lo > 1) bar = xcd_barrier_post((unsigned*)(ws + WS_CTL) + CW_BAR, MISC + 8);
#define IN(k) (lo <= (k) && (k) < hi)
#define SEAM(k) do { if (IN(k) && IN((k) + 1)) xcd_barrier(bar); } while (0)
#ifndef DUP_PHASE
#define DUP_PHASE -1
#endif
#define REPS(k) ((DUP_PHASE) == (k) ? 2 : 1)
#define REP(k) for (int rep_ = 0; rep_ < REPS(k); ++rep_, (rep_ < REPS(k) ? xcd_barrier(bar) : (void)0))

    bf16_t* WGU = (bf16_t*)(ws + WS_WGU); bf16_t* WDt = (bf16_t*)(ws + WS_WD); bf16_t* WIN = (bf16_t*)(ws + WS_WIN); bf16_t* WCO = (bf16_t*)(ws + WS_WCO);
    bf16_t* WGLU = (bf16_t*)(ws + WS_WGLU); bf16_t* WOt = (bf16_t*)(ws + WS_WO); bf16_t* XA = (bf16_t*)(ws + WS_XA);
    bf16_t* R0 = (bf16_t*)(ws + WS_R); bf16_t* R1 = (bf16_t*)(ws + WS_R + SLOT); bf16_t* R2 = (bf16_t*)(ws + WS_R + 2 * SLOT); bf16_t* R3 = (bf16_t*)(ws + WS_R + 3 * SLOT); bf16_t* R4 = (bf16_t*)(ws + WS_R + 4 * SLOT);
    bf16_t* HB = R0;
    bf16_t* WGU1 = (bf16_t*)a.out; bf16_t* WD1 = WGU1 + (size_t)2 * FF * D;
    float* ss0 = (float*)(ws + WS_SS); float* ss1 = (float*)(ws + WS_SS + SS_BYTES); float* ss2 = (float*)(ws + WS_SS + 2 * SS_BYTES); float* ss3 = (float*)(ws + WS_SS + 3 * SS_BYTES);
    float* Y = a.out + O_Y;
    u32x2* PD2 = (u32x2*)((unsigned char*)a.out + 17 * MiB); u32x2* PDO = (u32x2*)a.out; u32x2* PD9 = (u32x2*)(ws + WS_XA);
    const int gw = vcu * 8 + wave, NGW = G * 8;

    if (IN(0)) REP(0) {
        const bool tables_first = (bx & 1) != 0;
        if (tables_first) for (int job = vcu; job < NG * 4; job += G) ssm_tables_job(a, lds, job >> 2, job & 3, tid);
        conv_range(a, lds, 0, 2 * IT_GU, gw, NGW, wave, lane);
        for (int m0 = gw; m0 < M; m0 += 4 * NGW) {
            f32x4 v[4][4]; int mr[4];
#pragma unroll
            for (int r = 0; r < 4; ++r) { const int m = m0 + r * NGW; mr[r] = m < M ? m : m0; const float* xr = (mr[r] < MP) ? a.in[0] + (size_t)mr[r] * D : a.in[1] + (size_t)(mr[r] - MP) * D;
#pragma unroll
                for (int j = 0; j < 4; ++j) v[r][j] = ((const f32x4*)xr)[lane + 64 * j]; }
#pragma unroll
            for (int r = 0; r < 4; ++r) { if (r > 0 && m0 + r * NGW >= M) break; float sq = 0.f;
#pragma unroll
                for (int j = 0; j < 4; ++j) sq += (v[r][j][0] * v[r][j][0] + v[r][j][1] * v[r][j][1]) + (v[r][j][2] * v[r][j][2] + v[r][j][3] * v[r][j][3]);
                sq = wave_sum(sq);
#pragma unroll
                for (int j = 0; j < 4; ++j) { u32x2 w; w.x = cvt_pk_bf16(v[r][j][0], v[r][j][1]); w.y = cvt_pk_bf16(v[r][j][2], v[r][j][3]); ((u32x2*)(XA + (size_t)mr[r] * D))[lane + 64 * j] = w; }
                if (lane == 0) *(f32x4*)(ss0 + (size_t)mr[r] * 4) = (f32x4){sq, 0.f, 0.f, 0.f}; }
        }
        __syncthreads();
        if (!tables_first) for (int job = vcu; job < NG * 4; job += G) ssm_tables_job(a, lds, job >> 2, job & 3, tid);
    }
    SEAM(0);
    if (IN(1)) REP(1) { pg8::Gemm g{XA, WGU1, M, 2 * FF, D, 2 * D, 32}; pg8::StaticOrder S; S.init(M, 2 * FF, D, G, bx, 1); pg8::EpiSwiGLU E{HB, ss0}; pg8::gemm_phase<false>(lds, g, S, E, nullptr, nullptr);
        if (S.r > 0 && bx >= S.r) { const int nw = (G - S.r) * 8; conv_range(a, lds, 2 * IT_GU, IT_FFN, (bx - S.r) * 8 + wave, nw, wave, lane); __syncthreads(); } }
    SEAM(1);
    if (IN(2)) REP(2) { pg8::Gemm g{HB, WD1, M, D, FF, 2 * FF, 32}; pg8::StaticOrder S; S.init(M, D, FF, G, bx, NSPLIT); pg8::EpiResid<true, false, true> E{nullptr, nullptr, XA, nullptr, XA, ss1, 0.5f};   pg8::gemm_phase<true>(lds, g, S, E, PD2, (unsigned*)(ws + WS_CTL) + CW_CNT + 0 * 2048);
        { const int nt_ = S.ns > 1 ? S.r * S.ns : 0; if (bx >= nt_ && nt_ < G) { const int nw = (G - nt_) * 8; conv_range(a, lds, ITB_WIN, (G - nt_ > NG) ? ITB_GLU : ITB_END, (bx - nt_) * 8 + wave, nw, wave, lane); __syncthreads(); } } }
    SEAM(2);
    if (IN(3)) { pg8::Gemm g{XA, WIN, M, NIN, D, 2 * D, 32}; pg8::ZFirstOrder S; unsigned* zdone = (unsigned*)(ws + WS_CTL) + CW_ZF; S.init(G, bx, zdone);
        pg8::EpiMixIn E{R0, R1, R2, (unsigned char*)R3, (unsigned char*)R4, ss1, a.out};
        pg8::gemm_phase<false>(lds, g, S, E, nullptr, nullptr);
        const int ntot = S.nA + S.nB, rlast = ntot - ((ntot - 1) / G) * G;
        const bool all_conv = (rlast == G);
        if (all_conv || bx >= rlast) {
            if (tid == 0) { unsigned sp = 0; while (__hip_atomic_load(zdone, __ATOMIC_RELAXED, __HIP_MEMORY_SCOPE_AGENT) < (unsigned)S.publishers()) { __builtin_amdgcn_s_sleep(2); if (++sp > (1u << 22)) break; }
                __builtin_amdgcn_fence(__ATOMIC_ACQUIRE, "agent"); asm volatile("s_waitcnt vmcnt(0)" ::: "memory"); }
            __syncthreads();
            const int cw = all_conv ? bx : bx - rlast, ncw = all_conv ? G : G - rlast, nruns = ncw * 4;
            const float* wc = a.in[11]; const float* cstate = a.in[2]; const bf16_t* Z = R0; bf16_t* BG = R1;
            const int run = cw * 4 + (tid >> 7), c0 = (tid & 127) * 8;
            const int r0 = (int)(((long)run * M) / nruns), r1 = (int)(((long)(run + 1) * M) / nruns);
            const f32x8 w0 = ld_f32x8(wc + c0), w1 = ld_f32x8(wc + D + c0), w2 = ld_f32x8(wc + 2 * D + c0); f32x8 z1 = (f32x8)(0.f), z2 = (f32x8)(0.f);
            { const bool st = (r0 < MP) ? ((r0 & 4095) == 0) : (((r0 - MP) & 31) == 0);
              if (!st) { const bool st1 = (r0 < MP) ? (((r0 - 1) & 4095) == 0) : (((r0 - 1 - MP) & 31) == 0);
                  z1 = bf8_to_f32(*(const u32x4*)(Z + (size_t)(r0 - 1) * D + c0));
                  if (!st1) z2 = bf8_to_f32(*(const u32x4*)(Z + (size_t)(r0 - 2) * D + c0));
                  else if (r0 - 1 >= MP) { const int sq = (r0 - 1 - MP) >> 5; z2 = ld_f32x8(cstate + ((size_t)sq * 2 + 1) * D + c0); } } }
            int r = r0;
            for (; r + 9 <= r1; r += 9) { int rr = r; asm volatile("" : "+v"(rr)); conv_rows<9>(cstate, Z, BG, BG, rr, c0, w0, w1, w2, z1, z2); }
            for (; r + 4 <= r1; r += 4) { int rr = r; asm volatile("" : "+v"(rr)); conv_rows<4>(cstate, Z, BG, BG, rr, c0, w0, w1, w2, z1, z2); }
            for (; r < r1; ++r) { int rr = r; asm volatile("" : "+v"(rr)); conv_rows<1>(cstate, Z, BG, BG, rr, c0, w0, w1, w2, z1, z2); }
        }
    }
    SEAM(3);

    if (IN(5)) { pg8::Gemm g{R1, WCO, M, D, D, 2 * D, 32}; pg8::StaticOrder S; S.init(M, D, D, G, bx, NSPLIT); pg8::EpiConvOut E{(const unsigned char*)R3, R0}; pg8::gemm_phase<true>(lds, g, S, E, PDO, (unsigned*)(ws + WS_CTL) + CW_CNT + 1 * 2048);
        { const int ntail = S.ns > 1 ? S.r * S.ns : 0;
          for (int item = vcu; item < NB * NG; item += G) { const int g = item & 63, seq = item >> 6; SsmFrags F; ssm_item_begin(a, lds, g, seq * SEQ, F, tid);
              for (int t = 0; t < 4; ++t) ssm_tile<false>(a, lds, g, seq * SEQ + t * 1024, t, t == 0, t == 3, seq, F, t < 3, tid, R2 + ((size_t)g * M + seq * SEQ + t * 1024) * 16); }
          const int nfree = G - ntail;
          for (int j = (bx >= ntail ? bx - ntail : bx + nfree); j < NG; j += G) { SsmFrags F; ssm_item_begin(a, lds, j, MP, F, tid); ssm_tile<true>(a, lds, j, MP, 0, true, true, 0, F, false, tid, R2 + ((size_t)j * M + MP) * 16); }
          if (nfree > NG && bx >= ntail + NG) { __syncthreads(); conv_range(a, lds, ITB_GLU, ITB_END, (bx - ntail - NG) * 8 + wave, (nfree - NG) * 8, wave, lane); __syncthreads(); }
        }
    }
    SEAM(5);
    if (IN(6)) REP(6) { pg8::Gemm g{R2, WGLU, M, 2 * D, D, 32, 32u * M}; pg8::StaticOrder S; S.init(M, 2 * D, D, G, bx, NSPLIT); pg8::EpiGlu E{R0, (const unsigned char*)R4, R0}; pg8::gemm_phase<true>(lds, g, S, E, PDO, (unsigned*)(ws + WS_CTL) + CW_CNT + 2 * 2048); }
    SEAM(6);
    if (IN(7)) { pg8::Gemm g{R0, WOt, M, D, D, 2 * D, 32}; pg8::StaticOrder S; S.init(M, D, D, G, bx, NSPLIT); pg8::EpiResid<true, false, true> E{nullptr, nullptr, XA, nullptr, R4, ss2, 1.0f}; pg8::gemm_phase<true>(lds, g, S, E, PDO, (unsigned*)(ws + WS_CTL) + CW_CNT + 3 * 2048);
        { const int nt_ = S.ns > 1 ? S.r * S.ns : 0; if (bx >= nt_ && nt_ < G) { conv_range(a, lds, ITB_FFN2, ITB_FFN2 + 2 * IT_GU, (bx - nt_) * 8 + wave, (G - nt_) * 8, wave, lane); __syncthreads(); } } }
    SEAM(7);
    if (IN(8)) REP(8) { pg8::Gemm g{R4, WGU, M, 2 * FF, D, 2 * D, 32}; pg8::StaticOrder S; S.init(M, 2 * FF, D, G, bx, 1); pg8::EpiSwiGLU E{HB, ss2}; pg8::gemm_phase<false>(lds, g, S, E, nullptr, nullptr);
        if (S.r > 0 && bx >= S.r) { conv_range(a, lds, ITB_FFN2 + 2 * IT_GU, ITB_WIN, (bx - S.r) * 8 + wave, (G - S.r) * 8, wave, lane); __syncthreads(); } else if (S.r == 0) { conv_range(a, lds, ITB_FFN2 + 2 * IT_GU, ITB_WIN, bx * 8 + wave, G * 8, wave, lane); __syncthreads(); } }
    SEAM(8);
    const bool fuse_final = (G == 256);
    if (IN(9)) { pg8::Gemm g{HB, WDt, M, D, FF, 2 * FF, 32}; pg8::StaticOrder S;
        if (fuse_final && S.init_tailpanels(M, D, FF, G, bx, MS / 256)) {
            unsigned* fc = (unsigned*)(ws + WS_CTL) + CW_FIN;
            pg8::EpiFinal E{R4, Y, ss3, fc, fc + 64 * (M / 256), a.in[27], 0.5f}; pg8::gemm_phase<true>(lds, g, S, E, PD9, (unsigned*)(ws + WS_CTL) + CW_CNT + 4 * 2048);
        }
    }
    SEAM(9);
#undef IN
#undef SEAM
}

extern "C" void kernel_launch(void* const* d_in, const int* in_sizes, int n_in, void* d_out, int out_size, void* d_ws, size_t ws_size, hipStream_t stream) {
    static int grid = 0;
    if (grid == 0) {
        if (n_in != 28 || ws_size < WS_END) { fprintf(stderr, "kernel_launch: unexpected inputs (n_in %d, ws %zu, need %zu)\n", n_in, ws_size, (size_t)WS_END); grid = -1; return; }
        int dev = 0, cus = 0;
        if (hipGetDevice(&dev) != hipSuccess || hipDeviceGetAttribute(&cus, hipDeviceAttributeMultiprocessorCount, dev) != hipSuccess) { grid = -1; return; }
        if (hipFuncSetAttribute((const void*)mk_fwd, hipFuncAttributeMaxDynamicSharedMemorySize, LDS_BYTES) != hipSuccess) { fprintf(stderr, "kernel_launch: hipFuncSetAttribute failed\n"); grid = -1; return; }
        int per_cu = 0;
        if (hipOccupancyMaxActiveBlocksPerMultiprocessor(&per_cu, (const void*)mk_fwd, 512, LDS_BYTES) != hipSuccess || per_cu < 1) fprintf(stderr, "kernel_launch: occupancy query says %d blocks/CU\n", per_cu);
        (void)hipGetLastError();
        grid = cus > 256 ? 256 : cus;
    }
    if (grid < 0) return;
    (void)hipMemsetAsync((char*)d_ws + WS_CTL, 0, CTL_ZERO_BYTES, stream);
    Args a{};
    for (int i = 0; i < 28; ++i) a.in[i] = (const float*)d_in[i];
    a.out = (float*)d_out; a.ws = (unsigned char*)d_ws;
#if MK_N_LAUNCHES == 1
    a.ph_lo = 0; a.ph_hi = NPHASE;
    hipLaunchKernelGGL(mk_fwd, dim3(grid), dim3(512), LDS_BYTES, stream, a);
#else
    for (int p = 0; p < NPHASE; ++p) { a.ph_lo = p; a.ph_hi = p + 1; hipLaunchKernelGGL(mk_fwd, dim3(grid), dim3(512), LDS_BYTES, stream, a); }
#endif
}
```

Before: 998.6 us.

## Vectorize sigmoid epilogues, specialize mix-in epilogue by kind, stage norms via LDS

Several unrelated tweaks across the persistent megakernel. Sigmoid math in the SwiGLU, GLU, gating and GELU epilogues is batched through a vectorized sigmoid8 helper. The mix-in epilogue is template-specialized per column-panel kind to remove runtime branching. RMS partial sums are prefetched into LDS with global_load_lds. Per-XCD aggregation is added for the z-done counter, split-K tail tile/part assignment is remapped, inputs and weights are read with nontemporal loads, and acquire fences in the barrier are reordered. Each change trims issue or synchronization overhead, but the fence reordering and counter aggregation add correctness risk.

```diff
diff --git a/kernel.hip b/kernel.hip
--- a/kernel.hip
+++ b/kernel.hip
@@ -35,6 +35,14 @@
 __device__ __forceinline__ float bf_hi(unsigned w) { return __uint_as_float(w & 0xffff0000u); }
 __device__ __forceinline__ float sigmoid_f(float v) { return __builtin_amdgcn_rcpf(1.0f + __builtin_amdgcn_exp2f(-1.4426950409f * v)); }
 __device__ __forceinline__ float silu_f(float v) { return v * sigmoid_f(v); }
+__device__ __forceinline__ void sigmoid8(const f32x4& x0, const f32x4& x1, float scale, f32x4& r0, f32x4& r1) {
+    const f32x4 a0 = x0 * scale, a1 = x1 * scale; f32x4 e0, e1;
+#pragma unroll
+    for (int j = 0; j < 4; ++j) { e0[j] = __builtin_amdgcn_exp2f(a0[j]); e1[j] = __builtin_amdgcn_exp2f(a1[j]); }
+    e0 = e0 + 1.0f; e1 = e1 + 1.0f;
+#pragma unroll
+    for (int j = 0; j < 4; ++j) { r0[j] = __builtin_amdgcn_rcpf(e0[j]); r1[j] = __builtin_amdgcn_rcpf(e1[j]); }
+}
 __device__ __forceinline__ float gelu_tanh_f(float v) { return v * sigmoid_f(1.5957691216f * (v + 0.044715f * v * v * v)); }
 
 __device__ __forceinline__ void st16_wt(void* p, u32x4 v) { asm volatile("global_store_dwordx4 %0, %1, off sc1\n\ts_nop 1" :: "v"(p), "v"(v) : "memory"); }
@@ -58,6 +66,7 @@
 constexpr int SCR_OFF = RING_BYTES;
 constexpr int LDS_BYTES = 163840;
 constexpr int LDSCTL_OFF = LDS_BYTES - 512;
+constexpr int SSB_OFF = SCR_OFF + 8192;
 
 namespace pg8 {
 constexpr int BM = 256, BK = 64, HALF = 128, HTB = HALF * BK * 2, NXCD = 8, WGM = 8;
@@ -85,7 +94,8 @@
         u.kt0 = 0; u.nkt = nkt; u.part = -1; u.tidx = 0;
         if (ns > 1) {
             const bool has_tail = c < r * ns;
-            if (has_tail && i == 0) { u.tidx = c / ns; u.part = c % ns; tile(q * G + u.tidx, u);
+            if (has_tail && i == 0) { if (ns == 8 && (r & 7) == 0) { const int k = c >> 3; u.tidx = (c & 7) + 8 * (k >> 3); u.part = k & 7; } else { u.tidx = c / ns; u.part = c % ns; }
+                tile(q * G + u.tidx, u);
                 const int pairs = nkt / 2, p0 = u.part * pairs / ns, p1 = (u.part + 1) * pairs / ns; u.kt0 = 2 * p0; u.nkt = 2 * (p1 - p0); return true; }
             const int j = has_tail ? i - 1 : i; if (j >= q) return false;
             tile(j * G + c, u); return true; }
@@ -96,8 +106,8 @@
 
 constexpr int ZF_N1 = 12;
 struct ZFirstOrder {
-    StaticOrder A, B; int nA, nB, G, c, nkt, last_a; unsigned* done;
-    __device__ __forceinline__ void init(int G_, int c_, unsigned* done_) { G = G_; c = c_; done = done_; A.init(M, ZF_N1 * BM, D, G_, c_, 1); B.init(M, (NIN / BM - ZF_N1) * BM, D, G_, c_, 1); nA = A.nwg; nB = B.nwg; nkt = D / BK;
+    StaticOrder A, B; int nA, nB, G, c, nkt, last_a; unsigned* done; unsigned* zx; unsigned xcd; volatile LAS unsigned* xst;
+    __device__ __forceinline__ void init(int G_, int c_, unsigned* done_, unsigned* zx_, unsigned xcd_, volatile LAS unsigned* xst_) { G = G_; c = c_; done = done_; zx = zx_; xcd = xcd_; xst = xst_; A.init(M, ZF_N1 * BM, D, G_, c_, 1); B.init(M, (NIN / BM - ZF_N1) * BM, D, G_, c_, 1); nA = A.nwg; nB = B.nwg; nkt = D / BK;
         last_a = (c < nA) ? (nA - 1 - c) / G : -1; }
     __device__ __forceinline__ bool next(int i, Unit& u) const {
         u.kt0 = 0; u.nkt = nkt; u.part = -1; u.tidx = 0; const int L = i * G + c;
@@ -108,7 +118,11 @@
     __device__ __forceinline__ void after_unit(int ui, int tid) const {
         if (ui != last_a) return;
         asm volatile("s_waitcnt vmcnt(0)" ::: "memory"); __syncthreads();
-        if (tid == 0) { __builtin_amdgcn_fence(__ATOMIC_RELEASE, "agent"); asm volatile("s_waitcnt vmcnt(0)" ::: "memory"); __hip_atomic_fetch_add(done, 1u, __ATOMIC_RELAXED, __HIP_MEMORY_SCOPE_AGENT); }
+        if (tid == 0) {
+            const unsigned nl = (xst != nullptr && nA >= G) ? xst[0] : 0u;
+            if (nl == 0u) { __builtin_amdgcn_fence(__ATOMIC_RELEASE, "agent"); asm volatile("s_waitcnt vmcnt(0)" ::: "memory"); __hip_atomic_fetch_add(done, 1u, __ATOMIC_RELAXED, __HIP_MEMORY_SCOPE_AGENT); }
+            else { const unsigned old_ = __hip_atomic_fetch_add(zx + 64 * xcd, 1u, __ATOMIC_RELAXED, __HIP_MEMORY_SCOPE_AGENT);
+                if (old_ + 1u == nl) { __builtin_amdgcn_fence(__ATOMIC_RELEASE, "agent"); asm volatile("s_waitcnt vmcnt(0)" ::: "memory"); __hip_atomic_fetch_add(done, nl, __ATOMIC_RELAXED, __HIP_MEMORY_SCOPE_AGENT); } } }
     }
     __device__ __forceinline__ int publishers() const { return nA < G ? nA : G; }
     __device__ __forceinline__ bool has_last_round_unit() const { return ((nA + nB - 1) / G) * G + c < nA + nB; }
@@ -120,18 +134,16 @@
 
 typedef f32x4 Slice[2][2];
 struct EpiSwiGLU {
-    static constexpr bool PERM = true, IDEM = true, RSCALE = true, FINAL = false; static constexpr int BATCH = 1;
+    static constexpr bool PERM = true, IDEM = true, RSCALE = true, FINAL = false; static constexpr int BATCH = 1, KINDS = 1;
     bf16_t* H; const float* ss;
     struct In {};
     __device__ __forceinline__ In load(const Unit&, int, int, int, int, int, int) const { return In{}; }
-    __device__ __forceinline__ void rows(const Slice& v, const In&, const Unit& u, int ai, int m, int wr, int wc, int fr, int fq, LAS float* scr) const {
-        const int rt = ai * HALF + wr * 64 + m * 16 + fr, row = u.pm * BM + rt, col0 = u.pn * HALF + wc * 32 + 8 * fq; const float s = scr[rt], s2 = s * s, sl = -1.4426950409f * s;
-        float o[8];
-#pragma unroll
-        for (int n = 0; n < 2; ++n)
-#pragma unroll
-            for (int j = 0; j < 4; ++j) { const float gg = v[0][n][j]; o[n * 4 + j] = (gg * v[1][n][j]) * (s2 * __builtin_amdgcn_rcpf(1.0f + __builtin_amdgcn_exp2f(gg * sl))); }
-        u32x4 w; w.x = cvt_pk_bf16(o[0], o[1]); w.y = cvt_pk_bf16(o[2], o[3]); w.z = cvt_pk_bf16(o[4], o[5]); w.w = cvt_pk_bf16(o[6], o[7]);
+    __device__ __forceinline__ void rows(const Slice& v, const In& in, const Unit& u, int ai, int m, int wr, int wc, int fr, int fq, LAS float* scr) const { rows_s(v, in, u, ai, m, wr, wc, fr, fq, scr[ai * HALF + wr * 64 + m * 16 + fr]); }
+    __device__ __forceinline__ void rows_s(const Slice& v, const In&, const Unit& u, int ai, int m, int wr, int wc, int fr, int fq, float s) const {
+        const int rt = ai * HALF + wr * 64 + m * 16 + fr, row = u.pm * BM + rt, col0 = u.pn * HALF + wc * 32 + 8 * fq; const float s2 = s * s, sl = -1.4426950409f * s;
+        f32x4 r0, r1; sigmoid8(v[0][0], v[0][1], sl, r0, r1);
+        const f32x4 o0 = (v[0][0] * v[1][0]) * (r0 * s2), o1 = (v[0][1] * v[1][1]) * (r1 * s2);
+        u32x4 w; w.x = cvt_pk_bf16(o0[0], o0[1]); w.y = cvt_pk_bf16(o0[2], o0[3]); w.z = cvt_pk_bf16(o1[0], o1[1]); w.w = cvt_pk_bf16(o1[2], o1[3]);
         st16(H + (size_t)row * FF + col0, w);
     }
     __device__ __forceinline__ void finish(const Unit&, LAS unsigned char*, int, int) const {}
@@ -139,7 +151,7 @@
 
 template <bool BASE_BF16, bool OUT_F32, bool OUT_BF16>
 struct EpiResid {
-    static constexpr bool PERM = true, IDEM = true, RSCALE = false, FINAL = false; static constexpr int BATCH = 4;
+    static constexpr bool PERM = true, IDEM = true, RSCALE = false, FINAL = false; static constexpr int BATCH = 8, KINDS = 1;
     const float* base_p; const float* base_s; const bf16_t* base_b; float* out; bf16_t* xb; float* ss; float alpha;
     struct In { f32x4 b[2][2]; u32x4 w[2]; };
     __device__ __forceinline__ In load(const Unit& u, int ai, int m, int wr, int wc, int fr, int fq) const {
@@ -172,41 +184,45 @@
 };
 
 struct EpiMixIn {
-    static constexpr bool PERM = true, IDEM = true, RSCALE = true, FINAL = false; static constexpr int BATCH = 1;
+    static constexpr bool PERM = true, IDEM = true, RSCALE = true, FINAL = false; static constexpr int BATCH = 1, KINDS = 5;
     bf16_t *Z, *BG, *U; unsigned char *SG8C, *SG8S; const float* ss; float* dout;
     struct In {};
     __device__ __forceinline__ In load(const Unit&, int, int, int, int, int, int) const { return In{}; }
-    __device__ __forceinline__ void rows(const Slice& v, const In&, const Unit& u, int ai, int m, int wr, int wc, int fr, int fq, LAS float* scr) const {
-        const int rt = ai * HALF + wr * 64 + m * 16 + fr, row = u.pm * BM + rt; const int pn = u.pn; const float s = scr[rt];
-        if (pn < 8) {
-            const int col = pn * HALF + wc * 32 + 8 * fq; float o[8];
-#pragma unroll
-            for (int n = 0; n < 2; ++n)
-#pragma unroll
-                for (int j = 0; j < 4; ++j) o[n * 4 + j] = (s * v[0][n][j]) * (s * v[1][n][j]);
-            u32x4 w; w.x = cvt_pk_bf16(o[0], o[1]); w.y = cvt_pk_bf16(o[2], o[3]); w.z = cvt_pk_bf16(o[4], o[5]); w.w = cvt_pk_bf16(o[6], o[7]);
+    __device__ __forceinline__ int kind(const Unit& u) const { const int pn = u.pn; if (pn >= 16) return 3; if (pn >= 12) return 2; if (pn >= 8) return 1; return (u.pm >= MP / BM || (u.pm & (SEQ / BM - 1)) == SEQ / BM - 1) ? 4 : 0; }
+    template <int KIND>
+    __device__ __forceinline__ void rows_k(const Slice& v, const In&, const Unit& u, int ai, int m, int wr, int wc, int fr, int fq, float s) const {
+        const int rt = ai * HALF + wr * 64 + m * 16 + fr, row = u.pm * BM + rt; const int pn = u.pn;
+        if constexpr (KIND == 0 || KIND == 4) {
+            const int col = pn * HALF + wc * 32 + 8 * fq; const float s2 = s * s;
+            const f32x4 o0 = (v[0][0] * v[1][0]) * s2, o1 = (v[0][1] * v[1][1]) * s2;
+            u32x4 w; w.x = cvt_pk_bf16(o0[0], o0[1]); w.y = cvt_pk_bf16(o0[2], o0[3]); w.z = cvt_pk_bf16(o1[0], o1[1]); w.w = cvt_pk_bf16(o1[2], o1[3]);
             st16(Z + (size_t)row * D + col, w);
-            int t, seq; float* cs;
-            if (row < MP) { seq = row >> 12; t = (row & 4095) - (SEQ - 2); cs = dout + O_CONVP; } else { const int r2 = row - MP; seq = r2 >> 5; t = (r2 & 31) - (DSEQ - 2); cs = dout + O_CONVS; }
-            if (t >= 0) { float* p = cs + ((size_t)seq * 2 + t) * D + col; *(f32x4*)p = (f32x4){o[0], o[1], o[2], o[3]}; *(f32x4*)(p + 4) = (f32x4){o[4], o[5], o[6], o[7]}; }
+            if constexpr (KIND == 4) { int t, seq; float* cs;
+                if (row < MP) { seq = row >> 12; t = (row & 4095) - (SEQ - 2); cs = dout + O_CONVP; } else { const int r2 = row - MP; seq = r2 >> 5; t = (r2 & 31) - (DSEQ - 2); cs = dout + O_CONVS; }
+                if (t >= 0) { float* p = cs + ((size_t)seq * 2 + t) * D + col; *(f32x4*)p = o0; *(f32x4*)(p + 4) = o1; } }
         } else {
 #pragma unroll
-            for (int bj = 0; bj < 2; ++bj) { const int cc = (pn & 3) * BM + bj * HALF + wc * 32 + 8 * fq; float o[8];
-#pragma unroll
-                for (int n = 0; n < 2; ++n)
-#pragma unroll
-                    for (int j = 0; j < 4; ++j) { const float x = s * v[bj][n][j]; o[n * 4 + j] = (pn >= 16) ? sigmoid_f(x) : x; }
-                if (pn >= 16) { const u32x2 g8 = pack_unorm8(o); st8((pn < 20 ? SG8C : SG8S) + (size_t)row * D + cc, g8); }
-                else { u32x4 w; w.x = cvt_pk_bf16(o[0], o[1]); w.y = cvt_pk_bf16(o[2], o[3]); w.z = cvt_pk_bf16(o[4], o[5]); w.w = cvt_pk_bf16(o[6], o[7]);
-                    if (pn < 12) st16(BG + (size_t)row * D + cc, w);
+            for (int bj = 0; bj < 2; ++bj) { const int cc = (pn & 3) * BM + bj * HALF + wc * 32 + 8 * fq;
+                if constexpr (KIND == 3) { f32x4 r0, r1; sigmoid8(v[bj][0], v[bj][1], -1.4426950409f * s, r0, r1); float o[8];
+#pragma unroll
+                    for (int j = 0; j < 4; ++j) { o[j] = r0[j]; o[4 + j] = r1[j]; }
+                    const u32x2 g8 = pack_unorm8(o); st8((pn < 20 ? SG8C : SG8S) + (size_t)row * D + cc, g8); }
+                else { const f32x4 o0 = v[bj][0] * s, o1 = v[bj][1] * s;
+                    u32x4 w; w.x = cvt_pk_bf16(o0[0], o0[1]); w.y = cvt_pk_bf16(o0[2], o0[3]); w.z = cvt_pk_bf16(o1[0], o1[1]); w.w = cvt_pk_bf16(o1[2], o1[3]);
+                    if constexpr (KIND == 1) st16(BG + (size_t)row * D + cc, w);
                     else st16(U + ((size_t)(cc >> 4) * M + row) * 16 + (cc & 15), w); } }
         }
     }
+    __device__ __forceinline__ void rows(const Slice& v, const In& in, const Unit& u, int ai, int m, int wr, int wc, int fr, int fq, LAS float* scr) const {
+        const float s = scr[ai * HALF + wr * 64 + m * 16 + fr];
+        switch (kind(u)) { case 0: rows_k<0>(v, in, u, ai, m, wr, wc, fr, fq, s); break; case 1: rows_k<1>(v, in, u, ai, m, wr, wc, fr, fq, s); break; case 2: rows_k<2>(v, in, u, ai, m, wr, wc, fr, fq, s); break;
+            case 3: rows_k<3>(v, in, u, ai, m, wr, wc, fr, fq, s); break; default: rows_k<4>(v, in, u, ai, m, wr, wc, fr, fq, s); break; }
+    }
     __device__ __forceinline__ void finish(const Unit&, LAS unsigned char*, int, int) const {}
 };
 
 struct EpiConvOut {
-    static constexpr bool PERM = true, IDEM = true, RSCALE = false, FINAL = false; static constexpr int BATCH = 8;
+    static constexpr bool PERM = true, IDEM = true, RSCALE = false, FINAL = false; static constexpr int BATCH = 8, KINDS = 1;
     const unsigned char* G8; bf16_t* T;
     struct In { u32x2 g[2]; };
     __device__ __forceinline__ In load(const Unit& u, int ai, int m, int wr, int wc, int fr, int fq) const {
@@ -227,7 +243,7 @@
 };
 
 struct EpiGlu {
-    static constexpr bool PERM = true, IDEM = true, RSCALE = false, FINAL = false; static constexpr int BATCH = 8;
+    static constexpr bool PERM = true, IDEM = true, RSCALE = false, FINAL = false; static constexpr int BATCH = 8, KINDS = 1;
     const bf16_t* T0; const unsigned char* SG8; bf16_t* MG;
     struct In { u32x4 t; u32x2 g; };
     __device__ __forceinline__ In load(const Unit& u, int ai, int m, int wr, int wc, int fr, int fq) const {
@@ -239,10 +255,9 @@
         const u32x4 t = in.t; const u32x2 g = in.g; float o[8];
         const float tv[8] = {bf_lo(t.x), bf_hi(t.x), bf_lo(t.y), bf_hi(t.y), bf_lo(t.z), bf_hi(t.z), bf_lo(t.w), bf_hi(t.w)};
         const float gv[8] = {unorm8(g.x, 0), unorm8(g.x, 1), unorm8(g.x, 2), unorm8(g.x, 3), unorm8(g.y, 0), unorm8(g.y, 1), unorm8(g.y, 2), unorm8(g.y, 3)};
-#pragma unroll
-        for (int n = 0; n < 2; ++n)
-#pragma unroll
-            for (int j = 0; j < 4; ++j) o[n * 4 + j] = tv[n * 4 + j] + gv[n * 4 + j] * v[0][n][j] * sigmoid_f(v[1][n][j]);
+        f32x4 r0, r1; sigmoid8(v[1][0], v[1][1], -1.4426950409f, r0, r1);
+#pragma unroll
+        for (int j = 0; j < 4; ++j) { o[j] = tv[j] + gv[j] * v[0][0][j] * r0[j]; o[4 + j] = tv[4 + j] + gv[4 + j] * v[0][1][j] * r1[j]; }
         u32x4 w; w.x = cvt_pk_bf16(o[0], o[1]); w.y = cvt_pk_bf16(o[2], o[3]); w.z = cvt_pk_bf16(o[4], o[5]); w.w = cvt_pk_bf16(o[6], o[7]);
         st16(MG + off, w);
     }
@@ -284,8 +299,7 @@
         if (mine) { const f32x4 p = *(const LAS f32x4*)(scr + tid * 4); __hip_atomic_store((unsigned*)(xs + (size_t)(u.pm * BM + tid) * 4 + u.pn), __float_as_uint((p[0] + p[1]) + (p[2] + p[3])), __ATOMIC_RELAXED, __HIP_MEMORY_SCOPE_AGENT); }
         asm volatile("s_waitcnt vmcnt(0)" ::: "memory");
         if (lane == 0) __hip_atomic_fetch_add(c, 1u, __ATOMIC_RELAXED, __HIP_MEMORY_SCOPE_AGENT);
-        if (wid == 0) { unsigned sp = 0; while ((unsigned)__builtin_amdgcn_readfirstlane(__hip_atomic_load(c, __ATOMIC_RELAXED, __HIP_MEMORY_SCOPE_AGENT)) < 32u) { __builtin_amdgcn_s_sleep(2); if (++sp > (1u << 22)) break; }
-            __builtin_amdgcn_fence(__ATOMIC_ACQUIRE, "agent"); }
+        if (wid == 0) { unsigned sp = 0; while ((unsigned)__builtin_amdgcn_readfirstlane(__hip_atomic_load(c, __ATOMIC_RELAXED, __HIP_MEMORY_SCOPE_AGENT)) < 32u) { __builtin_amdgcn_s_sleep(2); if (++sp > (1u << 22)) break; } }
         asm volatile("s_waitcnt vmcnt(0) lgkmcnt(0)" ::: "memory"); __builtin_amdgcn_s_barrier(); asm volatile("" ::: "memory");
         if (mine) { const unsigned* sl = (const unsigned*)(xs + (size_t)(u.pm * BM + tid) * 4); float t = 0.f;
 #pragma unroll
@@ -302,25 +316,47 @@
     }
 };
 
+__device__ __forceinline__ void stage_ss(const float* ss, int pm, int par, LAS unsigned char* lds, int tid) {
+    const int wid = __builtin_amdgcn_readfirstlane(tid >> 6);
+    __builtin_amdgcn_global_load_lds((const unsigned*)(ss + (size_t)(pm * BM + (tid & 255)) * 4), (LAS unsigned*)(lds + SSB_OFF + par * 4096 + (wid & 3) * 1024), 16, 0, 0);
+}
 template <class Epi>
 __device__ __forceinline__ void run_epilogue(const Epi& E, const Acc& acc, const Unit& u, int wr, int wc, int fr, int fq, LAS unsigned char* lds, int tid, int par, bool has_next, int next_pm) {
+    asm volatile("" : "+v"(fr), "+v"(fq));
     LAS float* scr = (LAS float*)(lds + SCR_OFF);
     LAS float* tab = scr + 1024 + par * 256;
-    f32x4 nx = {1.f, 1.f, 1.f, 1.f};
-    if constexpr (Epi::RSCALE) { if (has_next) nx = *(const f32x4*)(E.ss + (size_t)(next_pm * BM + (tid & 255)) * 4); }
+    if constexpr (Epi::RSCALE) { if (has_next) stage_ss(E.ss, next_pm, par ^ 1, lds, tid); }
     constexpr int NB = Epi::BATCH;
+    float sc[8];
+    if constexpr (Epi::RSCALE) {
+#pragma unroll
+        for (int h = 0; h < 2; ++h) { f32x4 pp[4];
+#pragma unroll
+            for (int k = 0; k < 4; ++k) pp[k] = *(const LAS f32x4*)(lds + SSB_OFF + par * 4096 + (h * HALF + wr * 64 + k * 16 + fr) * 16);
+            asm volatile("s_waitcnt lgkmcnt(0)" ::: "memory");
+#pragma unroll
+            for (int k = 0; k < 4; ++k) sc[h * 4 + k] = __builtin_amdgcn_rsqf(((pp[k][0] + pp[k][1]) + (pp[k][2] + pp[k][3])) * (1.0f / D) + RMS_EPS); } }
+    if constexpr (Epi::KINDS > 1) {
+        const int kd = E.kind(u);
+#define PG8_KIND_BODY(KD) { _Pragma("unroll") for (int k = 0; k < 8; ++k) { const int ai = k >> 2, m = k & 3; \
+            const Slice v = {{acc[ai][0][m][0], acc[ai][0][m][1]}, {acc[ai][1][m][0], acc[ai][1][m][1]}}; E.template rows_k<KD>(v, typename Epi::In{}, u, ai, m, wr, wc, fr, fq, sc[k]); } }
+        if (kd == 0) PG8_KIND_BODY(0) else if (kd == 1) PG8_KIND_BODY(1) else if (kd == 2) PG8_KIND_BODY(2) else if (kd == 3) PG8_KIND_BODY(3) else PG8_KIND_BODY(4)
+#undef PG8_KIND_BODY
+    } else {
 #pragma unroll
     for (int k0 = 0; k0 < 8; k0 += NB) { typename Epi::In in[NB];
 #pragma unroll
         for (int k = 0; k < NB; ++k) in[k] = E.load(u, (k0 + k) >> 2, (k0 + k) & 3, wr, wc, fr, fq);
 #pragma unroll
         for (int k = 0; k < NB; ++k) { const int ai = (k0 + k) >> 2, m = (k0 + k) & 3;
-            const Slice v = {{acc[ai][0][m][0], acc[ai][0][m][1]}, {acc[ai][1][m][0], acc[ai][1][m][1]}}; E.rows(v, in[k], u, ai, m, wr, wc, fr, fq, Epi::RSCALE ? tab : scr); } }
-    if (Epi::RSCALE && has_next) scr[1024 + (par ^ 1) * 256 + (tid & 255)] = rsqrtf(((nx[0] + nx[1]) + (nx[2] + nx[3])) * (1.0f / D) + RMS_EPS);
+            const Slice v = {{acc[ai][0][m][0], acc[ai][0][m][1]}, {acc[ai][1][m][0], acc[ai][1][m][1]}};
+            if constexpr (Epi::RSCALE) E.rows_s(v, in[k], u, ai, m, wr, wc, fr, fq, sc[k0 + k]); else E.rows(v, in[k], u, ai, m, wr, wc, fr, fq, scr); } }
+    }
     E.finish(u, lds, tid, -1);
 }
 __device__ __forceinline__ void store_partial(u32x2* P, int ns, const Acc& acc, const Unit& u, int tid) {
-    u32x2* p = P + ((size_t)(u.tidx * ns + u.part) * 32) * 512 + tid;
+    int tid_o = tid; asm volatile("" : "+v"(tid_o));
+    u32x2* p = P + ((size_t)(u.tidx * ns + u.part) * 32) * 512 + tid_o;
 #pragma unroll
     for (int ai = 0; ai < 2; ++ai)
 #pragma unroll
@@ -335,10 +371,10 @@
 __device__ __forceinline__ void gemm_phase(LAS unsigned char* lds, const Gemm g, const Ord& S, const Epi& E, u32x2* P, unsigned* cnt) {
     const int tid = threadIdx.x, wid = __builtin_amdgcn_readfirstlane(tid >> 6), lane = tid & 63, wr = wid >> 2, wc = wid & 3, fr = lane & 15, fq = lane >> 4;
     const int K = g.K;
-    unsigned voffA[2], voffB[2];
-#pragma unroll
-    for (int i = 0; i < 2; ++i) { int R, C; stage_rc(tid * 16 + i * 8192, R, C); const int Rb = Epi::PERM ? ((R & ~31) + perm32(R & 31)) : R;
-        voffA[i] = (unsigned)R * g.a_rs + (unsigned)(C >> 4) * g.a_gs + (unsigned)(C & 15) * 2u; voffB[i] = (unsigned)(Rb * K + C) * 2u; }
+    unsigned voffA, voffB;
+    { int R, C; stage_rc(tid * 16, R, C); const int Rb = Epi::PERM ? ((R & ~31) + perm32(R & 31)) : R;
+      voffA = (unsigned)R * g.a_rs + (unsigned)(C >> 4) * g.a_gs + (unsigned)(C & 15) * 2u; voffB = (unsigned)(Rb * K + C) * 2u; }
+    const size_t dltA = (size_t)64 * g.a_rs, dltB = (size_t)64 * K * 2;
     const size_t kstepA = (size_t)4 * g.a_gs, hstepA = (size_t)HALF * g.a_rs, tstepA = 2 * hstepA;
     const size_t kstepB = (size_t)(BK * 2), hstepB = (size_t)HALF * K * 2, tstepB = 2 * hstepB;
     const unsigned ldsw = (unsigned)wid * 1024u;
@@ -346,11 +382,16 @@
 #define PG8_SA(b, h) (((b) * 2 + (h)) * HTB)
 #define PG8_SB(b, h) ((4 + (b) * 2 + (h)) * HTB)
 #define PG8_STAGE(bufoff, gbase, voff) do { _Pragma("unroll") for (int _i = 0; _i < 2; ++_i) \
-        __builtin_amdgcn_global_load_lds((const unsigned*)((const char*)(gbase) + (voff)[_i]), (LAS unsigned*)(lds + (bufoff) + ldsw + _i * 8192), 16, 0, 0); } while (0)
+        __builtin_amdgcn_global_load_lds((const unsigned*)((const char*)(gbase) + (size_t)_i * dlt_##voff + (voff)), (LAS unsigned*)(lds + (bufoff) + ldsw + _i * 8192), 16, 0, 0); } while (0)
+#define dlt_voffA dltA
+#define dlt_voffB dltB
 #define PG8_LDA(dst, b, h) do { _Pragma("unroll") for (int m = 0; m < 4; ++m) _Pragma("unroll") for (int k = 0; k < 2; ++k) dst[m][k] = *(const LAS bf16x8*)(lds + PG8_SA(b, h) + aoff + m * 2048 + k * 1024); } while (0)
 #define PG8_LDB(dst, b, h) do { _Pragma("unroll") for (int n = 0; n < 2; ++n) _Pragma("unroll") for (int k = 0; k < 2; ++k) dst[n][k] = *(const LAS bf16x8*)(lds + PG8_SB(b, h) + boff + n * 2048 + k * 1024); } while (0)
 #define PG8_MMA(ai, bj, At, Bt) do { __builtin_amdgcn_s_setprio(1); _Pragma("unroll") for (int m = 0; m < 4; ++m) _Pragma("unroll") for (int n = 0; n < 2; ++n) _Pragma("unroll") for (int k = 0; k < 2; ++k) \
         acc[ai][bj][m][n] = __builtin_amdgcn_mfma_f32_16x16x32_bf16(Bt[n][k], At[m][k], acc[ai][bj][m][n], 0, 0, 0); __builtin_amdgcn_s_setprio(0); } while (0)
+#define PG8_MMAZ(ai, bj, At, Bt) do { __builtin_amdgcn_s_setprio(1); _Pragma("unroll") for (int m = 0; m < 4; ++m) _Pragma("unroll") for (int n = 0; n < 2; ++n) { \
+        acc[ai][bj][m][n] = __builtin_amdgcn_mfma_f32_16x16x32_bf16(Bt[n][0], At[m][0], (f32x4){0.f, 0.f, 0.f, 0.f}, 0, 0, 0); \
+        acc[ai][bj][m][n] = __builtin_amdgcn_mfma_f32_16x16x32_bf16(Bt[n][1], At[m][1], acc[ai][bj][m][n], 0, 0, 0); } __builtin_amdgcn_s_setprio(0); } while (0)
 #define PG8_WAIT_V(n) asm volatile("s_waitcnt vmcnt(" #n ")" ::: "memory")
 #define PG8_WAIT_L(n) asm volatile("s_waitcnt lgkmcnt(" #n ")" ::: "memory")
 #define PG8_BAR __builtin_amdgcn_s_barrier()
@@ -358,16 +399,8 @@
     Unit cur, nxt; int ui = 0;
     if (!S.next(0, cur)) return;
     Acc acc;
-#pragma unroll
-    for (int a = 0; a < 2; ++a)
-#pragma unroll
-        for (int b = 0; b < 2; ++b)
-#pragma unroll
-            for (int m = 0; m < 4; ++m)
-#pragma unroll
-                for (int n = 0; n < 2; ++n) acc[a][b][m][n] = (f32x4){0.f, 0.f, 0.f, 0.f};
     bf16x8 At[4][2], B0[2][2], B1[2][2];
-    if constexpr (Epi::RSCALE) { if (tid < 256) ((LAS float*)(lds + SCR_OFF))[1024 + tid] = rrms_of(E.ss, cur.pm * BM + tid); }
+    if constexpr (Epi::RSCALE) stage_ss(E.ss, cur.pm, 0, lds, tid);
     const char* cA = (const char*)g.A + (size_t)cur.pm * tstepA + (size_t)cur.kt0 * kstepA; const char* cB = (const char*)g.Bt + (size_t)cur.pn * tstepB + (size_t)cur.kt0 * kstepB;
 #if PG8_SP2
     PG8_STAGE(PG8_SB(0, 0), cB, voffB); PG8_STAGE(PG8_SB(0, 1), cB + hstepB, voffB); PG8_STAGE(PG8_SA(0, 0), cA, voffA); PG8_STAGE(PG8_SA(0, 1), cA + hstepA, voffA);
@@ -390,39 +423,22 @@
 #endif
         const char* nA = has_next ? (const char*)g.A + (size_t)nxt.pm * tstepA + (size_t)nxt.kt0 * kstepA : cA; const char* nB = has_next ? (const char*)g.Bt + (size_t)nxt.pn * tstepB + (size_t)nxt.kt0 * kstepB : cB;
         const int nt = cur.nkt;
-        for (int t = 0; t < nt; t += 2) {
-            const bool last = (t == nt - 2);
-            const char* a1 = cA + (size_t)(t + 1) * kstepA;
-            const char* a2 = last ? nA : cA + (size_t)(t + 2) * kstepA; const char* b2 = last ? nB : cB + (size_t)(t + 2) * kstepB;
-            const char* a3 = a2 + kstepA; const char* b3 = b2 + kstepB;
-#if PG8_SP2
-            PG8_LDB(B0, 0, 0); PG8_LDB(B1, 0, 1); PG8_SCHED; PG8_LDA(At, 0, 0); PG8_STAGE(PG8_SA(1, 1), a1 + hstepA, voffA);
-            PG8_WAIT_V(8); PG8_WAIT_L(0); PG8_BAR; PG8_MMA(0, 0, At, B0); PG8_MMA(0, 1, At, B1); PG8_BAR; PG8_SCHED;
-            PG8_LDA(At, 0, 1); PG8_STAGE(PG8_SB(0, 0), b2, voffB); PG8_STAGE(PG8_SB(0, 1), b2 + hstepB, voffB); PG8_STAGE(PG8_SA(0, 0), a2, voffA);
-            PG8_WAIT_V(8); PG8_WAIT_L(0); PG8_BAR; PG8_MMA(1, 0, At, B0); PG8_MMA(1, 1, At, B1); PG8_BAR; PG8_SCHED;
-            PG8_LDB(B0, 1, 0); PG8_LDB(B1, 1, 1); PG8_SCHED; PG8_LDA(At, 1, 0); PG8_STAGE(PG8_SA(0, 1), a2 + hstepA, voffA);
-            PG8_WAIT_V(8); PG8_WAIT_L(0); PG8_BAR; PG8_MMA(0, 0, At, B0); PG8_MMA(0, 1, At, B1); PG8_BAR; PG8_SCHED;
-            PG8_LDA(At, 1, 1); PG8_STAGE(PG8_SB(1, 0), b3, voffB); PG8_STAGE(PG8_SB(1, 1), b3 + hstepB, voffB); PG8_STAGE(PG8_SA(1, 0), a3, voffA);
-            PG8_WAIT_V(8); PG8_WAIT_L(0); PG8_BAR; PG8_MMA(1, 0, At, B0); PG8_MMA(1, 1, At, B1); PG8_BAR; PG8_SCHED;
-#else
-            PG8_LDB(B0, 0, 0); PG8_SCHED; PG8_LDA(At, 0, 0); PG8_STAGE(PG8_SA(1, 1), a1 + hstepA, voffA);
-            PG8_WAIT_L(8); PG8_BAR; PG8_WAIT_L(0); PG8_MMA(0, 0, At, B0); PG8_BAR; PG8_SCHED;
-            PG8_LDB(B1, 0, 1); PG8_STAGE(PG8_SB(0, 0), b2, voffB);
-            PG8_BAR; PG8_WAIT_L(0); PG8_MMA(0, 1, At, B1); PG8_BAR;
-            PG8_LDA(At, 0, 1); PG8_STAGE(PG8_SA(0, 0), a2, voffA);
-            PG8_BAR; PG8_WAIT_L(0); PG8_MMA(1, 0, At, B0); PG8_BAR; PG8_SCHED;
-            PG8_STAGE(PG8_SB(0, 1), b2 + hstepB, voffB);
-            PG8_WAIT_V(6); PG8_BAR; PG8_MMA(1, 1, At, B1); PG8_BAR;
-            PG8_LDB(B0, 1, 0); PG8_SCHED; PG8_LDA(At, 1, 0); PG8_STAGE(PG8_SA(0, 1), a2 + hstepA, voffA);
-            PG8_WAIT_L(8); PG8_BAR; PG8_WAIT_L(0); PG8_MMA(0, 0, At, B0); PG8_BAR; PG8_SCHED;
-            PG8_LDB(B1, 1, 1); PG8_STAGE(PG8_SB(1, 0), b3, voffB);
-            PG8_BAR; PG8_WAIT_L(0); PG8_MMA(0, 1, At, B1); PG8_BAR;
-            PG8_LDA(At, 1, 1); PG8_STAGE(PG8_SA(1, 0), a3, voffA);
-            PG8_BAR; PG8_WAIT_L(0); PG8_MMA(1, 0, At, B0); PG8_BAR; PG8_SCHED;
-            PG8_STAGE(PG8_SB(1, 1), b3 + hstepB, voffB);
-            PG8_WAIT_V(6); PG8_BAR; PG8_MMA(1, 1, At, B1); PG8_BAR;
-#endif
-        }
+#define PG8_ITER(t, MM) do { \
+            const bool last = ((t) == nt - 2); \
+            const char* a1 = cA + (size_t)((t) + 1) * kstepA; \
+            const char* a2 = last ? nA : cA + (size_t)((t) + 2) * kstepA; const char* b2 = last ? nB : cB + (size_t)((t) + 2) * kstepB; \
+            const char* a3 = a2 + kstepA; const char* b3 = b2 + kstepB; \
+            PG8_LDB(B0, 0, 0); PG8_LDB(B1, 0, 1); PG8_SCHED; PG8_LDA(At, 0, 0); PG8_STAGE(PG8_SA(1, 1), a1 + hstepA, voffA); \
+            PG8_WAIT_V(8); PG8_WAIT_L(0); PG8_BAR; MM(0, 0, At, B0); MM(0, 1, At, B1); PG8_BAR; PG8_SCHED; \
+            PG8_LDA(At, 0, 1); PG8_STAGE(PG8_SB(0, 0), b2, voffB); PG8_STAGE(PG8_SB(0, 1), b2 + hstepB, voffB); PG8_STAGE(PG8_SA(0, 0), a2, voffA); \
+            PG8_WAIT_V(8); PG8_WAIT_L(0); PG8_BAR; MM(1, 0, At, B0); MM(1, 1, At, B1); PG8_BAR; PG8_SCHED; \
+            PG8_LDB(B0, 1, 0); PG8_LDB(B1, 1, 1); PG8_SCHED; PG8_LDA(At, 1, 0); PG8_STAGE(PG8_SA(0, 1), a2 + hstepA, voffA); \
+            PG8_WAIT_V(8); PG8_WAIT_L(0); PG8_BAR; PG8_MMA(0, 0, At, B0); PG8_MMA(0, 1, At, B1); PG8_BAR; PG8_SCHED; \
+            PG8_LDA(At, 1, 1); PG8_STAGE(PG8_SB(1, 0), b3, voffB); PG8_STAGE(PG8_SB(1, 1), b3 + hstepB, voffB); PG8_STAGE(PG8_SA(1, 0), a3, voffA); \
+            PG8_WAIT_V(8); PG8_WAIT_L(0); PG8_BAR; PG8_MMA(1, 0, At, B0); PG8_MMA(1, 1, At, B1); PG8_BAR; PG8_SCHED; } while (0)
+        PG8_ITER(0, PG8_MMAZ);
+        for (int t = 2; t < nt; t += 2) PG8_ITER(t, PG8_MMA);
+#undef PG8_ITER
         if (wr == 0) PG8_BAR;
 #ifdef KDUP
         if (do_epi) { _Pragma("unroll") for (int a_ = 0; a_ < 2; ++a_) _Pragma("unroll") for (int b_ = 0; b_ < 2; ++b_) _Pragma("unroll") for (int m_ = 0; m_ < 4; ++m_) _Pragma("unroll") for (int n_ = 0; n_ < 2; ++n_) acc[a_][b_][m_][n_] *= 0.5f; }
@@ -432,19 +448,19 @@
         else if (!SPLIT || cur.part < 0) { static_assert(!Epi::FINAL, "EDUP probe predates the fused final epilogue"); run_epilogue(E, acc, cur, wr, wc, fr, fq, lds, tid, ui & 1, false, 0); if (Epi::IDEM) { asm volatile("" ::: "memory"); run_epilogue(E, acc, cur, wr, wc, fr, fq, lds, tid, ui & 1, has_next, nxt.pm); } }
 #else
         else if (!SPLIT || cur.part < 0) {
-            if constexpr (Epi::FINAL) { LAS float* scr = (LAS float*)(lds + SCR_OFF);
+            if constexpr (Epi::FINAL) { LAS float* scr = (LAS float*)(lds + SCR_OFF); int fr_ = fr, fq_ = fq; asm volatile("" : "+v"(fr_), "+v"(fq_));
                 { typename Epi::In in[8];
 #pragma unroll
-                  for (int k = 0; k < 8; ++k) in[k] = E.load(cur, k >> 2, k & 3, wr, wc, fr, fq);
-#pragma unroll
-                  for (int k = 0; k < 8; ++k) { const int ai = k >> 2, m = k & 3; Slice v = {{acc[ai][0][m][0], acc[ai][0][m][1]}, {acc[ai][1][m][0], acc[ai][1][m][1]}}; E.pass1(v, in[k], cur, ai, m, wr, wc, fr, fq, scr);
+                  for (int k = 0; k < 8; ++k) in[k] = E.load(cur, k >> 2, k & 3, wr, wc, fr_, fq_);
+#pragma unroll
+                  for (int k = 0; k < 8; ++k) { const int ai = k >> 2, m = k & 3; Slice v = {{acc[ai][0][m][0], acc[ai][0][m][1]}, {acc[ai][1][m][0], acc[ai][1][m][1]}}; E.pass1(v, in[k], cur, ai, m, wr, wc, fr_, fq_, scr);
                       acc[ai][0][m][0] = v[0][0]; acc[ai][0][m][1] = v[0][1]; acc[ai][1][m][0] = v[1][0]; acc[ai][1][m][1] = v[1][1]; } }
-                const typename Epi::Gv gv = E.load_g(cur, wc, fq);
+                const typename Epi::Gv gv = E.load_g(cur, wc, fq_);
                 E.exchange(cur, -1, lds, tid);
 #pragma unroll
                 for (int ai = 0; ai < 2; ++ai)
 #pragma unroll
-                    for (int m = 0; m < 4; ++m) { const Slice v = {{acc[ai][0][m][0], acc[ai][0][m][1]}, {acc[ai][1][m][0], acc[ai][1][m][1]}}; E.pass2(v, gv, cur, ai, m, wr, wc, fr, fq, scr); }
+                    for (int m = 0; m < 4; ++m) { const Slice v = {{acc[ai][0][m][0], acc[ai][0][m][1]}, {acc[ai][1][m][0], acc[ai][1][m][1]}}; E.pass2(v, gv, cur, ai, m, wr, wc, fr_, fq_, scr); }
             } else run_epilogue(E, acc, cur, wr, wc, fr, fq, lds, tid, ui & 1, has_next, nxt.pm);
             S.after_unit(ui, tid);
         }
@@ -459,8 +475,9 @@
             const int sel = cur.part, sai = sel >> 2, sm = sel & 3; LAS float* scr = (LAS float*)(lds + SCR_OFF);
             Slice v = {{{0.f, 0.f, 0.f, 0.f}, {0.f, 0.f, 0.f, 0.f}}, {{0.f, 0.f, 0.f, 0.f}, {0.f, 0.f, 0.f, 0.f}}};
             { u32x2 t[8][2][2];
-#pragma unroll
-              for (int pp = 0; pp < 8; ++pp) { const u32x2* p = P + ((size_t)(cur.tidx * 8 + pp) * 32) * 512 + tid;
+              int tid_o = tid; asm volatile("" : "+v"(tid_o));
+#pragma unroll
+              for (int pp = 0; pp < 8; ++pp) { const u32x2* p = P + ((size_t)(cur.tidx * 8 + pp) * 32) * 512 + tid_o;
 #pragma unroll
                   for (int bj = 0; bj < 2; ++bj)
 #pragma unroll
@@ -477,16 +494,6 @@
             else { const typename Epi::In fin = E.load(fu, sai, sm, wr, wc, fr, fq); E.rows(v, fin, fu, sai, sm, wr, wc, fr, fq, scr); E.finish(fu, lds, tid, sel); }
         }
         if (!has_next) break;
-        if (do_epi) {
-#pragma unroll
-        for (int a = 0; a < 2; ++a)
-#pragma unroll
-            for (int b = 0; b < 2; ++b)
-#pragma unroll
-                for (int m = 0; m < 4; ++m)
-#pragma unroll
-                    for (int n = 0; n < 2; ++n) acc[a][b][m][n] = (f32x4){0.f, 0.f, 0.f, 0.f};
-        }
         cur = nxt; cA = nA; cB = nB; ++ui;
         if (wr == 1) PG8_BAR;
     }
@@ -495,9 +502,12 @@
 #undef PG8_SA
 #undef PG8_SB
 #undef PG8_STAGE
+#undef dlt_voffA
+#undef dlt_voffB
 #undef PG8_LDA
 #undef PG8_LDB
 #undef PG8_MMA
+#undef PG8_MMAZ
 #undef PG8_WAIT_V
 #undef PG8_WAIT_L
 #undef PG8_BAR
@@ -523,6 +533,7 @@
 static_assert(WS_WO + (size_t)D * D * 2 <= WS_XA && WS_XA + SLOT <= WS_R && WS_END <= 256 * MiB && (size_t)M * FF * 2 <= 4 * SLOT, "d_ws map");
 constexpr int CW_BAR = 1024;
 constexpr int CW_FIN = 16384;
+constexpr int CW_ZX = 24576;
 constexpr int CW_ZF = 4992;
 constexpr int CW_CNT = 5120;
 
@@ -576,11 +587,12 @@
             if (og + 1u == (tg + 1u) * nx) xb_add(&bar[XB_TOPGEN], 1u);
             else XB_SPIN(xb_ld(&bar[XB_TOPGEN]) == tg, bar);
             __builtin_amdgcn_fence(__ATOMIC_ACQUIRE, "agent");
+            asm volatile("s_waitcnt vmcnt(0)" ::: "memory");
             xb_add(&bar[XB_XGEN(b.x)], 1u);
             asm volatile("s_waitcnt vmcnt(0)" ::: "memory");
         } else {
+            __builtin_amdgcn_fence(__ATOMIC_ACQUIRE, "agent");
             XB_SPIN(xb_ld(&bar[XB_XGEN(b.x)]) == gen, bar);
-            __builtin_amdgcn_fence(__ATOMIC_ACQUIRE, "agent");
             asm volatile("s_waitcnt vmcnt(0)" ::: "memory");
         }
     }
@@ -602,7 +614,7 @@
     const int l15 = lane & 15, q = lane >> 4;
     f32x4 v[16];
 #pragma unroll
-    for (int i = 0; i < 16; ++i) v[i] = *(const f32x4*)(W + (size_t)(k0 + 4 * i + q) * N + n0 + 4 * l15);
+    for (int i = 0; i < 16; ++i) v[i] = __builtin_nontemporal_load((const f32x4*)(W + (size_t)(k0 + 4 * i + q) * N + n0 + 4 * l15));
 #pragma unroll
     for (int i = 0; i < 16; ++i) { const int kk = 4 * i + q; const float gsc = gain ? gain[k0 + kk] : 1.0f; LAS float* d = scr + kk * 65 + 4 * l15;
         d[0] = v[i][0] * gsc; d[1] = v[i][1] * gsc; d[2] = v[i][2] * gsc; d[3] = v[i][3] * gsc; }
@@ -771,8 +783,10 @@
 #pragma unroll
                 for (int rb = 0; rb < 4; ++rb) avc[rb] = avn[rb]; }
 #pragma unroll
-            for (int rb = 0; rb < 4; ++rb) { u32x2 w; w.x = cvt_pk_bf16(gelu_tanh_f(acc[t2][rb][0]), gelu_tanh_f(acc[t2][rb][1])); w.y = cvt_pk_bf16(gelu_tanh_f(acc[t2][rb][2]), gelu_tanh_f(acc[t2][rb][3]));
-                *(LAS u32x2*)(lds + L_SL + (rb * 16 + l15) * 528 + i * 32 + q * 8) = w; } }
+            for (int rb = 0; rb < 4; rb += 2) { const f32x4 y0 = acc[t2][rb], y1 = acc[t2][rb + 1]; f32x4 r0, r1;
+                sigmoid8(y0 * (1.0f + 0.044715f * y0 * y0), y1 * (1.0f + 0.044715f * y1 * y1), -1.4426950409f * 1.5957691216f, r0, r1);
+                const f32x4 o0 = y0 * r0, o1 = y1 * r1; u32x2 w0, w1; w0.x = cvt_pk_bf16(o0[0], o0[1]); w0.y = cvt_pk_bf16(o0[2], o0[3]); w1.x = cvt_pk_bf16(o1[0], o1[1]); w1.y = cvt_pk_bf16(o1[2], o1[3]);
+                *(LAS u32x2*)(lds + L_SL + (rb * 16 + l15) * 528 + i * 32 + q * 8) = w0; *(LAS u32x2*)(lds + L_SL + ((rb + 1) * 16 + l15) * 528 + i * 32 + q * 8) = w1; } }
     }
     LBAR();
 #pragma unroll
@@ -862,13 +876,13 @@
     if (IN(0)) REP(0) {
         const bool tables_first = (bx & 1) != 0;
         if (tables_first) for (int job = vcu; job < NG * 4; job += G) ssm_tables_job(a, lds, job >> 2, job & 3, tid);
-        conv_range(a, lds, 0, 2 * IT_GU, gw, NGW, wave, lane);
+        conv_range(a, lds, 0, 2 * IT_GU, wave * G + vcu, NGW, wave, lane);
         for (int m0 = gw; m0 < M; m0 += 4 * NGW) {
             f32x4 v[4][4]; int mr[4];
 #pragma unroll
             for (int r = 0; r < 4; ++r) { const int m = m0 + r * NGW; mr[r] = m < M ? m : m0; const float* xr = (mr[r] < MP) ? a.in[0] + (size_t)mr[r] * D : a.in[1] + (size_t)(mr[r] - MP) * D;
 #pragma unroll
-                for (int j = 0; j < 4; ++j) v[r][j] = ((const f32x4*)xr)[lane + 64 * j]; }
+                for (int j = 0; j < 4; ++j) v[r][j] = __builtin_nontemporal_load((const f32x4*)xr + lane + 64 * j); }
 #pragma unroll
             for (int r = 0; r < 4; ++r) { if (r > 0 && m0 + r * NGW >= M) break; float sq = 0.f;
 #pragma unroll
@@ -888,7 +902,7 @@
     if (IN(2)) REP(2) { pg8::Gemm g{HB, WD1, M, D, FF, 2 * FF, 32}; pg8::StaticOrder S; S.init(M, D, FF, G, bx, NSPLIT); pg8::EpiResid<true, false, true> E{nullptr, nullptr, XA, nullptr, XA, ss1, 0.5f};   pg8::gemm_phase<true>(lds, g, S, E, PD2, (unsigned*)(ws + WS_CTL) + CW_CNT + 0 * 2048);
         { const int nt_ = S.ns > 1 ? S.r * S.ns : 0; if (bx >= nt_ && nt_ < G) { const int nw = (G - nt_) * 8; conv_range(a, lds, ITB_WIN, (G - nt_ > NG) ? ITB_GLU : ITB_END, (bx - nt_) * 8 + wave, nw, wave, lane); __syncthreads(); } } }
     SEAM(2);
-    if (IN(3)) { pg8::Gemm g{XA, WIN, M, NIN, D, 2 * D, 32}; pg8::ZFirstOrder S; unsigned* zdone = (unsigned*)(ws + WS_CTL) + CW_ZF; S.init(G, bx, zdone);
+    if (IN(3)) { pg8::Gemm g{XA, WIN, M, NIN, D, 2 * D, 32}; pg8::ZFirstOrder S; unsigned* zdone = (unsigned*)(ws + WS_CTL) + CW_ZF; S.init(G, bx, zdone, (unsigned*)(ws + WS_CTL) + CW_ZX, bar.x, bar.st);
         pg8::EpiMixIn E{R0, R1, R2, (unsigned char*)R3, (unsigned char*)R4, ss1, a.out};
         pg8::gemm_phase<false>(lds, g, S, E, nullptr, nullptr);
         const int ntot = S.nA + S.nB, rlast = ntot - ((ntot - 1) / G) * G;
```

Result: faster. 942.2 us (-5.6%).
